# Kernel optimization log

Measured on AMD Instinct MI355X. Metric: run time of the kernel, lower is better.

## Reference

```python
"""One inference step of a hybrid autoregressive decoder trunk (DEPTH layers).

Each layer: pre-RMSNorm -> ONE combined input projection whose columns are partitioned into
  branch A: RWKV-7 time mixing (per-column token shift, data-dependent decay, delta-rule vector-valued
            state update, per-head group norm, bonus term) times a SiLU gate path
  branch B: DSA-style sparse attention: lightweight indexer I[t,s] = sum_h w[t,h] relu(q_idx[t,h].k_idx[s]),
            top-k = min(256, L/4) admissible keys gathered per query, QK-norm, shared T5 relative bias,
            GQA, times a SiLU gate path
  merge gates: per-channel sigmoid gates (one per branch)
Each branch is projected to D_MODEL, gated, summed, then one output projection and a residual add.

Inputs:
  x_prompt    (BATCH, SEQ, D_MODEL)            new sequences, positions 0..SEQ-1
  x_sample    (DEC_BATCH, DEC_SEQ, D_MODEL)    new tokens at positions PAST_LEN..PAST_LEN+DEC_SEQ-1
  cache_k     (DEPTH, N_PHYS, PAGE_SIZE, ATT_KV_HEADS, ATT_HEAD)  paged QK-normed keys
  cache_v     (DEPTH, N_PHYS, PAGE_SIZE, ATT_KV_HEADS, ATT_HEAD)  paged values
  cache_kidx  (DEPTH, N_PHYS, PAGE_SIZE, IDX_DIM)                 paged indexer keys
  state_wkv   (DEPTH, DEC_BATCH, RWKV_HEADS, RWKV_HEAD, RWKV_HEAD) RWKV-7 state [value, key]
  state_shift (DEPTH, DEC_BATCH, RWKV_COLS)    previous token row of the RWKV projected columns
  page_table  (DEC_BATCH, N_PAGES) int32, N_PAGES = PAST_LEN // PAGE_SIZE
Output tuple:
  y_prompt     (BATCH, SEQ, D_MODEL)
  y_sample     (DEC_BATCH, DEC_SEQ, D_MODEL)
  k_prompt     (DEPTH, BATCH, SEQ, ATT_KV_HEADS, ATT_HEAD)
  v_prompt     (DEPTH, BATCH, SEQ, ATT_KV_HEADS, ATT_HEAD)
  kidx_prompt  (DEPTH, BATCH, SEQ, IDX_DIM)
  wkv_prompt   (DEPTH, BATCH, RWKV_HEADS, RWKV_HEAD, RWKV_HEAD)
  shift_prompt (DEPTH, BATCH, RWKV_COLS)
  k_sample     (DEPTH, DEC_BATCH, DEC_SEQ, ATT_KV_HEADS, ATT_HEAD)
  v_sample     (DEPTH, DEC_BATCH, DEC_SEQ, ATT_KV_HEADS, ATT_HEAD)
  kidx_sample  (DEPTH, DEC_BATCH, DEC_SEQ, IDX_DIM)
  wkv_sample   (DEPTH, DEC_BATCH, RWKV_HEADS, RWKV_HEAD, RWKV_HEAD)
  shift_sample (DEPTH, DEC_BATCH, RWKV_COLS)
"""
import math
import jax, jax.numpy as jnp
from jax import lax
import numpy as np

D_MODEL = 1024
BATCH = 8
SEQ = 2048
DEPTH = 1
DEC_BATCH = 128
DEC_SEQ = 4
PAST_LEN = 2048
PAGE_SIZE = 128

RWKV_HEAD = 64
D_RWKV = D_MODEL
RWKV_HEADS = D_RWKV // RWKV_HEAD
R_DECAY = 64
R_ICL = 64
LNX_EPS = 64e-5
ATT_HEAD = 64
D_ATT = D_MODEL
ATT_HEADS = D_ATT // ATT_HEAD
ATT_KV_HEADS = 2
ATT_GROUP = ATT_HEADS // ATT_KV_HEADS
IDX_HEADS = 8
IDX_DIM = 64
TOPK_MAX = 256
QBLOCK = 128
REL_BUCKETS = 32
REL_MAX_DIST = 128
NORM_EPS = 1e-6
POOL_FACTOR = 1.25

RWKV_SIZES = (D_RWKV, D_RWKV, D_RWKV, D_RWKV, R_DECAY, R_ICL)
RWKV_COLS = sum(RWKV_SIZES)
ATT_SIZES = (D_ATT, ATT_KV_HEADS * ATT_HEAD, ATT_KV_HEADS * ATT_HEAD,
             IDX_HEADS * IDX_DIM, IDX_DIM, IDX_HEADS, D_ATT)
ATT_COLS = sum(ATT_SIZES)
GATE_SIZES = (D_MODEL, D_MODEL)
N_COLS = RWKV_COLS + ATT_COLS + sum(GATE_SIZES)


def _split(z, sizes):
    idx = np.cumsum(sizes)[:-1].tolist()
    return jnp.split(z, idx, axis=-1)


def _rmsnorm(x, g, eps):
    xf = x.astype(jnp.float32)
    y = xf * lax.rsqrt(jnp.mean(xf * xf, axis=-1, keepdims=True) + eps)
    return (y * g.astype(jnp.float32)).astype(x.dtype)


def _t5_bucket(dist):
    max_exact = REL_BUCKETS // 2
    d = jnp.maximum(dist, 0)
    df = jnp.maximum(d, 1).astype(jnp.float32)
    large = max_exact + (jnp.log(df / max_exact) / math.log(REL_MAX_DIST / max_exact)
                         * (REL_BUCKETS - max_exact)).astype(jnp.int32)
    large = jnp.minimum(large, REL_BUCKETS - 1)
    return jnp.where(d < max_exact, d, large)


def _wkv7_scan(r, w, k, v, kk, a, s0):
    def step(s, inp):
        r_t, w_t, k_t, v_t, kk_t, a_t = inp
        sa = jnp.einsum('bhij,bhj->bhi', s, -kk_t)
        s = (s * w_t[:, :, None, :] + sa[..., None] * (kk_t * a_t)[:, :, None, :]
             + v_t[..., None] * k_t[:, :, None, :])
        return s, jnp.einsum('bhij,bhj->bhi', s, r_t)
    xs = tuple(jnp.swapaxes(t, 0, 1) for t in (r, w, k, v, kk, a))
    s_T, out = lax.scan(step, s0, xs)
    return jnp.swapaxes(out, 0, 1), s_T


def _rwkv_branch(zr, shift_prev, s0, mu, w0, w2, a0, a2, k_k, k_a, r_k, lnx_g, lnx_b):
    B, T, _ = zr.shape
    f32 = jnp.float32
    prev = jnp.concatenate([shift_prev[:, None, :].astype(zr.dtype), zr[:, :-1]], axis=1)
    zs = zr + (prev - zr) * mu
    r, k, v, g, wd, ad = _split(zs, RWKV_SIZES)
    heads = lambda t: t.astype(f32).reshape(B, T, RWKV_HEADS, RWKV_HEAD)
    w_log = -jax.nn.softplus(-(w0 + jnp.tanh(wd) @ w2).astype(f32)) - 0.5
    decay = jnp.exp(-jnp.exp(w_log))
    a = jax.nn.sigmoid((a0 + ad @ a2).astype(f32))
    kk = heads(k * k_k)
    kk = kk / jnp.maximum(jnp.sqrt(jnp.sum(kk * kk, axis=-1, keepdims=True)), 1e-12)
    k_mod = heads(k.astype(f32) * (1.0 + (a - 1.0) * k_a.astype(f32)))
    r_h, v_h, a_h = heads(r), heads(v), heads(a)
    out, s_T = _wkv7_scan(r_h, heads(decay), k_mod, v_h, kk, a_h, s0.astype(f32))
    mean = jnp.mean(out, axis=-1, keepdims=True)
    var = jnp.mean(jnp.square(out - mean), axis=-1, keepdims=True)
    o = ((out - mean) * lax.rsqrt(var + LNX_EPS)).reshape(B, T, D_RWKV)
    o = o * lnx_g.astype(f32) + lnx_b.astype(f32)
    bonus = jnp.sum(r_h * k_mod * r_k.astype(f32), axis=-1, keepdims=True) * v_h
    o = (o + bonus.reshape(B, T, D_RWKV)) * jax.nn.silu(g.astype(f32))
    return o.astype(zr.dtype), s_T.astype(s0.dtype), zr[:, -1]


def _sparse_attend_block(q, qi, wi, qpos, k, v, ki, topk, rel_bias):
    B, Tq = q.shape[:2]
    L = k.shape[1]
    f32 = jnp.float32
    idx_logits = jnp.einsum('bthd,bsd->bths', qi.astype(f32), ki.astype(f32))
    score = jnp.einsum('bths,bth->bts', jax.nn.relu(idx_logits), wi.astype(f32))
    kpos = jnp.arange(L, dtype=jnp.int32)
    visible = kpos[None, :] <= qpos[:, None]
    score = jnp.where(visible[None], score, -jnp.inf)
    _, sel = lax.top_k(score, topk)
    gather = jax.vmap(lambda rows, ids: rows[ids])
    k_sel = gather(k, sel)
    v_sel = gather(v, sel)
    qg = q.reshape(B, Tq, ATT_KV_HEADS, ATT_GROUP, ATT_HEAD)
    logits = jnp.einsum('btkgd,btskd->btkgs', qg.astype(f32), k_sel.astype(f32)) * (ATT_HEAD ** -0.5)
    dist = qpos[None, :, None] - sel
    bias = rel_bias.astype(f32)[_t5_bucket(dist)]
    bias = bias.reshape(B, Tq, topk, ATT_KV_HEADS, ATT_GROUP).transpose(0, 1, 3, 4, 2)
    valid = (dist >= 0)[:, :, None, None, :]
    logits = jnp.where(valid, logits + bias, -jnp.inf)
    p = jax.nn.softmax(logits, axis=-1)
    o = jnp.einsum('btkgs,btskd->btkgd', p, v_sel.astype(f32))
    return o.reshape(B, Tq, D_ATT).astype(q.dtype)


def _attn_branch(za, k_past, v_past, ki_past, pos0, topk, qn_g, kn_g, rel_bias):
    B, T, _ = za.shape
    q, kn, vn, qi, kin, wi, g = _split(za, ATT_SIZES)
    q = _rmsnorm(q.reshape(B, T, ATT_HEADS, ATT_HEAD), qn_g, NORM_EPS)
    kn = _rmsnorm(kn.reshape(B, T, ATT_KV_HEADS, ATT_HEAD), kn_g, NORM_EPS)
    vn = vn.reshape(B, T, ATT_KV_HEADS, ATT_HEAD)
    qi = qi.reshape(B, T, IDX_HEADS, IDX_DIM) * (IDX_DIM ** -0.5)
    wi = wi * (IDX_HEADS ** -0.5)
    if k_past is None:
        k_all, v_all, ki_all = kn, vn, kin
    else:
        k_all = jnp.concatenate([k_past.astype(kn.dtype), kn], axis=1)
        v_all = jnp.concatenate([v_past.astype(vn.dtype), vn], axis=1)
        ki_all = jnp.concatenate([ki_past.astype(kin.dtype), kin], axis=1)
    blk = min(QBLOCK, T)
    nblk = T // blk
    qpos = pos0 + jnp.arange(T, dtype=jnp.int32)

    def to_blocks(t):
        return jnp.moveaxis(t.reshape(B, nblk, blk, *t.shape[2:]), 1, 0)

    def body(args):
        qb, qib, wib, pb = args
        return _sparse_attend_block(qb, qib, wib, pb, k_all, v_all, ki_all, topk, rel_bias)

    ob = lax.map(body, (to_blocks(q), to_blocks(qi), to_blocks(wi), qpos.reshape(nblk, blk)))
    o = jnp.moveaxis(ob, 0, 1).reshape(B, T, D_ATT)
    return o * jax.nn.silu(g), kn, vn, kin


def _layer(x, shift_prev, s0, k_past, v_past, ki_past, pos0, topk,
           norm_g, w_in, mu, w0, w2, a0, a2, k_k, k_a, r_k, lnx_g, lnx_b,
           qn_g, kn_g, rel_bias, w_pa, w_pb, w_out):
    xn = _rmsnorm(x, norm_g, NORM_EPS)
    z = xn @ w_in
    zr, za, zg = _split(z, (RWKV_COLS, ATT_COLS, sum(GATE_SIZES)))
    oa, s_T, last = _rwkv_branch(zr, shift_prev, s0, mu, w0, w2, a0, a2, k_k, k_a, r_k, lnx_g, lnx_b)
    ob, kn, vn, kin = _attn_branch(za, k_past, v_past, ki_past, pos0, topk, qn_g, kn_g, rel_bias)
    ga, gb = _split(zg, GATE_SIZES)
    merged = jax.nn.sigmoid(ga) * (oa @ w_pa) + jax.nn.sigmoid(gb) * (ob @ w_pb)
    return x + merged @ w_out, (kn, vn, kin, s_T, last)


def setup_inputs(seed: int = 0) -> dict:
    key = jax.random.key(seed)
    ks = jax.random.split(key, 32)
    f32 = jnp.float32
    n_pages = PAST_LEN // PAGE_SIZE
    n_phys = int(math.ceil(POOL_FACTOR * DEC_BATCH * n_pages))
    nrm = lambda k, shape, s: jax.random.normal(k, shape, f32) * s
    x_prompt = nrm(ks[0], (BATCH, SEQ, D_MODEL), 1.0)
    x_sample = nrm(ks[1], (DEC_BATCH, DEC_SEQ, D_MODEL), 1.0)
    cache_k = nrm(ks[2], (DEPTH, n_phys, PAGE_SIZE, ATT_KV_HEADS, ATT_HEAD), 1.0)
    cache_v = nrm(ks[3], (DEPTH, n_phys, PAGE_SIZE, ATT_KV_HEADS, ATT_HEAD), 1.0)
    cache_kidx = nrm(ks[4], (DEPTH, n_phys, PAGE_SIZE, IDX_DIM), 1.0)
    state_wkv = nrm(ks[5], (DEPTH, DEC_BATCH, RWKV_HEADS, RWKV_HEAD, RWKV_HEAD), 0.3)
    state_shift = nrm(ks[6], (DEPTH, DEC_BATCH, RWKV_COLS), 1.0)
    page_table = jax.random.permutation(ks[7], n_phys)[:DEC_BATCH * n_pages]
    page_table = page_table.reshape(DEC_BATCH, n_pages).astype(jnp.int32)
    norm_g = 1.0 + nrm(ks[8], (DEPTH, D_MODEL), 0.02)
    w_in = nrm(ks[9], (DEPTH, D_MODEL, N_COLS), D_MODEL ** -0.5)
    shift_mu = jax.random.uniform(ks[10], (DEPTH, RWKV_COLS), f32, 0.1, 0.9)
    w0 = jax.random.uniform(ks[11], (DEPTH, D_RWKV), f32, -5.0, 1.0)
    w2 = nrm(ks[12], (DEPTH, R_DECAY, D_RWKV), 0.1 * R_DECAY ** -0.5)
    a0 = nrm(ks[13], (DEPTH, D_RWKV), 0.1)
    a2 = nrm(ks[14], (DEPTH, R_ICL, D_RWKV), 0.5 * R_ICL ** -0.5)
    k_k = 0.85 + nrm(ks[15], (DEPTH, D_RWKV), 0.02)
    k_a = 1.0 + nrm(ks[16], (DEPTH, D_RWKV), 0.02)
    r_k = nrm(ks[17], (DEPTH, RWKV_HEADS, RWKV_HEAD), 0.1)
    lnx_g = 1.0 + nrm(ks[18], (DEPTH, D_RWKV), 0.02)
    lnx_b = nrm(ks[19], (DEPTH, D_RWKV), 0.02)
    q_norm_g = 1.0 + nrm(ks[20], (DEPTH, ATT_HEAD), 0.02)
    k_norm_g = 1.0 + nrm(ks[21], (DEPTH, ATT_HEAD), 0.02)
    rel_bias = nrm(ks[22], (REL_BUCKETS, ATT_HEADS), 0.5)
    w_pa = nrm(ks[23], (DEPTH, D_RWKV, D_MODEL), D_RWKV ** -0.5)
    w_pb = nrm(ks[24], (DEPTH, D_ATT, D_MODEL), D_ATT ** -0.5)
    w_out = nrm(ks[25], (DEPTH, D_MODEL, D_MODEL), D_MODEL ** -0.5)
    return {'x_prompt': x_prompt, 'x_sample': x_sample, 'cache_k': cache_k, 'cache_v': cache_v,
            'cache_kidx': cache_kidx, 'state_wkv': state_wkv, 'state_shift': state_shift,
            'page_table': page_table, 'norm_g': norm_g, 'w_in': w_in, 'shift_mu': shift_mu,
            'w0': w0, 'w2': w2, 'a0': a0, 'a2': a2, 'k_k': k_k, 'k_a': k_a, 'r_k': r_k,
            'lnx_g': lnx_g, 'lnx_b': lnx_b, 'q_norm_g': q_norm_g, 'k_norm_g': k_norm_g,
            'rel_bias': rel_bias, 'w_pa': w_pa, 'w_pb': w_pb, 'w_out': w_out}


def reference(x_prompt, x_sample, cache_k, cache_v, cache_kidx, state_wkv, state_shift, page_table,
              norm_g, w_in, shift_mu, w0, w2, a0, a2, k_k, k_a, r_k, lnx_g, lnx_b,
              q_norm_g, k_norm_g, rel_bias, w_pa, w_pb, w_out):
    bsz, seq = x_prompt.shape[0], x_prompt.shape[1]
    dec_bsz, dec_seq = x_sample.shape[0], x_sample.shape[1]
    past_len = page_table.shape[1] * cache_k.shape[2]
    topk_p = min(TOPK_MAX, seq // 4)
    topk_s = min(TOPK_MAX, (past_len + dec_seq) // 4)
    zero_shift = jnp.zeros((bsz, RWKV_COLS), x_prompt.dtype)
    zero_wkv = jnp.zeros((bsz, RWKV_HEADS, RWKV_HEAD, RWKV_HEAD), x_prompt.dtype)
    hp, hs = x_prompt, x_sample
    outs_p, outs_s = [], []
    for l in range(DEPTH):
        params = (norm_g[l], w_in[l], shift_mu[l], w0[l], w2[l], a0[l], a2[l], k_k[l], k_a[l], r_k[l],
                  lnx_g[l], lnx_b[l], q_norm_g[l], k_norm_g[l], rel_bias, w_pa[l], w_pb[l], w_out[l])
        hp, st_p = _layer(hp, zero_shift, zero_wkv, None, None, None, 0, topk_p, *params)
        gather_past = lambda pool: pool[l][page_table].reshape(dec_bsz, past_len, *pool.shape[3:])
        hs, st_s = _layer(hs, state_shift[l], state_wkv[l], gather_past(cache_k), gather_past(cache_v),
                          gather_past(cache_kidx), past_len, topk_s, *params)
        outs_p.append(st_p)
        outs_s.append(st_s)
    stk = lambda outs, i: jnp.stack([o[i] for o in outs], axis=0)
    return (hp, hs,
            stk(outs_p, 0), stk(outs_p, 1), stk(outs_p, 2), stk(outs_p, 3), stk(outs_p, 4),
            stk(outs_s, 0), stk(outs_s, 1), stk(outs_s, 2), stk(outs_s, 3), stk(outs_s, 4))
```

## Files before the change

kernel.hip:

```cpp
#include <hip/hip_runtime.h>
#include <cstdio>
#include <cstdint>

#ifndef MK_N_LAUNCHES
#define MK_N_LAUNCHES 1
#endif
#define PROBE_DUP -1
#define PROBE_SUB 15
#define PROBE_SKIPD 0
#define PROBE_PRE2 0
#define PROBE_SEQ2 0
#define PROBE_AT 0
#define PROBE_CH 0
#define PROBE_SKIPA 0
#define PROBE_SA 0
#define PROBE_SKIPC 0
#define REPS(k) (PROBE_DUP == (k) ? 2 : 1)

__device__ __forceinline__ int lane_now() { int l; asm volatile("v_mbcnt_lo_u32_b32 %0, -1, 0\n\tv_mbcnt_hi_u32_b32 %0, -1, %0" : "=v"(l)); return l; }
namespace pg8 {
#define PG8_LAS __attribute__((address_space(3)))
typedef unsigned short bf16_t;
typedef short bf16x8 __attribute__((ext_vector_type(8)));
typedef float f32x4 __attribute__((ext_vector_type(4)));
typedef unsigned u32x4 __attribute__((ext_vector_type(4)));
constexpr int BM = 256, BK = 64, HALF = 128, HTB = HALF * BK * 2  , STAGE_BYTES = 8 * HTB, NXCD = 8, WGM = 8;

__host__ __device__ __forceinline__ int lds_byte(int r, int c) { const int st = (r >> 4) * 2 + (c >> 5), rr = r & 15, cc = c & 31, ob = rr * 64 + cc * 2; return st * 1024 + (ob ^ (((ob >> 9) & 1) << 5)); }
__host__ __device__ __forceinline__ void stage_rc(int b, int& R, int& C) { const int st = b / 1024, sb = b % 1024, swz = sb ^ (((sb >> 9) & 1) << 5); R = (st >> 1) * 16 + swz / 64; C = (st & 1) * 32 + (swz % 64) / 2; }
__host__ __device__ __forceinline__ int perm32(int rho) { const int n = rho >> 4, i = rho & 15; return 8 * (i >> 2) + 4 * n + (i & 3); }

struct Unit { int pm, pn, half; };
struct Gemm { const bf16_t* A; const bf16_t* Bt; int M, N, K, lda, ldb; const bf16_t* A2; const bf16_t* Bt2; };

struct StaticOrder {
    int nM, nN, nwg, G, c;
    __host__ __device__ void init(int M, int N, int G_, int c_) { nM = M / BM; nN = N / BM; nwg = nM * nN; G = G_; c = c_; }
    __host__ __device__ bool next(int i, Unit& u) const {
        const long L = (long)i * G + c; if (L >= nwg) return false;
        int wgid = (int)L; { const int q = nwg / NXCD, r = nwg % NXCD, xcd = wgid % NXCD, off = wgid / NXCD; wgid = (xcd < r ? xcd * (q + 1) : r * (q + 1) + (xcd - r) * q) + off; }
        const int nig = WGM * nN, gid = wgid / nig, fm = gid * WGM, gsz = (nM - fm) < WGM ? (nM - fm) : WGM;
        u.pm = fm + ((wgid % nig) % gsz); u.pn = (wgid % nig) / gsz; u.half = 0; return true;
    }
    __device__ __forceinline__ void a_ready(const Unit&) const {}
    __device__ __forceinline__ void done(const Unit&) const {}
};
struct OneUnit {
    int pm, pn;
    __host__ __device__ bool next(int i, Unit& u) const { if (i != 0) return false; u.pm = pm; u.pn = pn; u.half = 0; return true; }
    __device__ __forceinline__ void a_ready(const Unit&) const {}
    __device__ __forceinline__ void done(const Unit&) const {}
};
struct TwoHalfOrder : StaticOrder {
    __host__ __device__ bool next(int i, Unit& u) const { if (!StaticOrder::next(i >> 1, u)) return false; u.half = i & 1; return true; }
};

__device__ __forceinline__ unsigned cvt_pk_bf16(float lo, float hi) { unsigned r; asm volatile("v_cvt_pk_bf16_f32 %0, %1, %2" : "=v"(r) : "v"(lo), "v"(hi)); return r; }

template <class Epi, class Sched>
__device__ __forceinline__ void gemm_phase(PG8_LAS unsigned char* lds, const Gemm g, const Sched& S, const Epi& E, int wave_) {
    const int wid = wave_, lane = lane_now(), tid = wid * 64 + lane,
              wr = wid >> 2, wc = wid & 3, fr = lane & 15, fq = lane >> 4;
    const int K = g.K, nt = K / BK;
    unsigned voffA[2], voffB[2];
#pragma unroll
    for (int i = 0; i < 2; ++i) { int R, C; stage_rc(tid * 16 + i * 8192, R, C); const int Rb = Epi::PERM ? ((R & ~31) + perm32(R & 31)) : R;
        voffA[i] = (unsigned)(R * g.lda + C) * 2u; voffB[i] = (unsigned)(Rb * g.ldb + C) * 2u; }
    const size_t kstep = (size_t)(BK * 2);
    const size_t hstepA = (size_t)HALF * g.lda * 2, hstepB = (size_t)HALF * g.ldb * 2;
    const size_t tstepA = 2 * hstepA, tstepB = 2 * hstepB;
    const unsigned ldsw = (unsigned)wid * 1024u;
    const int aoff = lds_byte(wr * 64 + fr, fq * 8), boff = lds_byte(wc * 32 + fr, fq * 8);
#define PG8_SA(b, h) (((b) * 2 + (h)) * HTB)
#define PG8_SB(b, h) ((4 + (b) * 2 + (h)) * HTB)
#define PG8_STAGE(bufoff, gbase, voff) do { _Pragma("unroll") for (int _i = 0; _i < 2; ++_i) \
        __builtin_amdgcn_global_load_lds((const unsigned*)((const char*)(gbase) + (voff)[_i]), (PG8_LAS unsigned*)(lds + (bufoff) + ldsw + _i * 8192), 16, 0, 0); } while (0)
#define PG8_LDA(dst, b, h) do { _Pragma("unroll") for (int m = 0; m < 4; ++m) _Pragma("unroll") for (int k = 0; k < 2; ++k) dst[m][k] = *(const PG8_LAS bf16x8*)(lds + PG8_SA(b, h) + aoff + m * 2048 + k * 1024); } while (0)
#define PG8_LDB(dst, b, h) do { _Pragma("unroll") for (int n = 0; n < 2; ++n) _Pragma("unroll") for (int k = 0; k < 2; ++k) dst[n][k] = *(const PG8_LAS bf16x8*)(lds + PG8_SB(b, h) + boff + n * 2048 + k * 1024); } while (0)
#define PG8_MMA(ai, bj, At, Bt) do { __builtin_amdgcn_s_setprio(1); _Pragma("unroll") for (int m = 0; m < 4; ++m) _Pragma("unroll") for (int n = 0; n < 2; ++n) _Pragma("unroll") for (int k = 0; k < 2; ++k) \
        acc[ai][bj][m][n] = __builtin_amdgcn_mfma_f32_16x16x32_bf16(Bt[n][k], At[m][k], acc[ai][bj][m][n], 0, 0, 0); __builtin_amdgcn_s_setprio(0); } while (0)
#define PG8_WAIT_V(n) asm volatile("s_waitcnt vmcnt(" #n ")" ::: "memory")
#define PG8_WAIT_L(n) asm volatile("s_waitcnt lgkmcnt(" #n ")" ::: "memory")
#define PG8_BAR __builtin_amdgcn_s_barrier()
#define PG8_SCHED __builtin_amdgcn_sched_barrier(0)
    Unit cur, nxt; int ui = 0;
    if (!S.next(0, cur)) return;
    f32x4 acc[2][2][4][2];
#pragma unroll
    for (int a = 0; a < 2; ++a)
#pragma unroll
        for (int b = 0; b < 2; ++b)
#pragma unroll
            for (int m = 0; m < 4; ++m)
#pragma unroll
                for (int n = 0; n < 2; ++n) acc[a][b][m][n] = (f32x4){0.f, 0.f, 0.f, 0.f};
    bf16x8 At[4][2], B0[2][2], B1[2][2];
    const char* cA = (const char*)(cur.half ? g.A2 : g.A) + (size_t)cur.pm * tstepA; const char* cB = (const char*)(cur.half ? g.Bt2 : g.Bt) + (size_t)cur.pn * tstepB;
    S.a_ready(cur);
    PG8_STAGE(PG8_SB(0, 0), cB, voffB); PG8_STAGE(PG8_SA(0, 0), cA, voffA); PG8_STAGE(PG8_SB(0, 1), cB + hstepB, voffB); PG8_STAGE(PG8_SA(0, 1), cA + hstepA, voffA);
    if (wr == 1) PG8_BAR;
    PG8_WAIT_V(4); PG8_BAR;
    PG8_STAGE(PG8_SB(1, 0), cB + kstep, voffB); PG8_STAGE(PG8_SA(1, 0), cA + kstep, voffA); PG8_STAGE(PG8_SB(1, 1), cB + hstepB + kstep, voffB);
    PG8_WAIT_V(6); PG8_BAR;
    for (;;) {
        const bool has_next = S.next(ui + 1, nxt);
        const char* nA = has_next ? (const char*)(nxt.half ? g.A2 : g.A) + (size_t)nxt.pm * tstepA : cA; const char* nB = has_next ? (const char*)(nxt.half ? g.Bt2 : g.Bt) + (size_t)nxt.pn * tstepB : cB;
        for (int t = 0; t < nt; t += 2) {
            const bool last = (t == nt - 2);
            const char* a1 = cA + (size_t)(t + 1) * kstep;
            const char* a2 = last ? nA : cA + (size_t)(t + 2) * kstep; const char* b2 = last ? nB : cB + (size_t)(t + 2) * kstep;
            const char* a3 = a2 + kstep; const char* b3 = b2 + kstep;
            if (last && has_next) S.a_ready(nxt);
            PG8_LDB(B0, 0, 0); PG8_SCHED; PG8_LDA(At, 0, 0); PG8_STAGE(PG8_SA(1, 1), a1 + hstepA, voffA);
            PG8_WAIT_L(8); PG8_BAR; PG8_WAIT_L(0); PG8_MMA(0, 0, At, B0); PG8_BAR; PG8_SCHED;
            PG8_LDB(B1, 0, 1); PG8_STAGE(PG8_SB(0, 0), b2, voffB);
            PG8_BAR; PG8_WAIT_L(0); PG8_MMA(0, 1, At, B1); PG8_BAR;
            PG8_LDA(At, 0, 1); PG8_STAGE(PG8_SA(0, 0), a2, voffA);
            PG8_BAR; PG8_WAIT_L(0); PG8_MMA(1, 0, At, B0); PG8_BAR; PG8_SCHED;
            PG8_STAGE(PG8_SB(0, 1), b2 + hstepB, voffB);
            PG8_WAIT_V(6); PG8_BAR; PG8_MMA(1, 1, At, B1); PG8_BAR;
            PG8_LDB(B0, 1, 0); PG8_SCHED; PG8_LDA(At, 1, 0); PG8_STAGE(PG8_SA(0, 1), a2 + hstepA, voffA);
            PG8_WAIT_L(8); PG8_BAR; PG8_WAIT_L(0); PG8_MMA(0, 0, At, B0); PG8_BAR; PG8_SCHED;
            PG8_LDB(B1, 1, 1); PG8_STAGE(PG8_SB(1, 0), b3, voffB);
            PG8_BAR; PG8_WAIT_L(0); PG8_MMA(0, 1, At, B1); PG8_BAR;
            PG8_LDA(At, 1, 1); PG8_STAGE(PG8_SA(1, 0), a3, voffA);
            PG8_BAR; PG8_WAIT_L(0); PG8_MMA(1, 0, At, B0); PG8_BAR; PG8_SCHED;
            PG8_STAGE(PG8_SB(1, 1), b3 + hstepB, voffB);
            PG8_WAIT_V(6); PG8_BAR; PG8_MMA(1, 1, At, B1); PG8_BAR;
        }
        E(acc, cur, wr, wc, fr, fq); S.done(cur);
        if (!has_next) break;
        if (!(Epi::MID && cur.half == 0))
#pragma unroll
        for (int a = 0; a < 2; ++a)
#pragma unroll
            for (int b = 0; b < 2; ++b)
#pragma unroll
                for (int m = 0; m < 4; ++m)
#pragma unroll
                    for (int n = 0; n < 2; ++n) acc[a][b][m][n] = (f32x4){0.f, 0.f, 0.f, 0.f};
        cur = nxt; cA = nA; cB = nB; ++ui;
    }
    PG8_WAIT_V(0);
    if (wr == 0) PG8_BAR;
    PG8_BAR;
#undef PG8_SA
#undef PG8_SB
#undef PG8_STAGE
#undef PG8_LDA
#undef PG8_LDB
#undef PG8_MMA
#undef PG8_WAIT_V
#undef PG8_WAIT_L
#undef PG8_BAR
#undef PG8_SCHED
}
}

constexpr int D = 1024, NB = 8, SEQ = 2048, DB = 128, DS = 4, PAST = 2048, PAGE = 128, NPAGES = 16;
constexpr int MP = NB * SEQ;
constexpr int MS = DB * DS;
constexpr int M = MP + MS;
constexpr int NCOLS = 9160, NZ = 9216;
constexpr int RW_COLS = 4224;
constexpr int C_R = 0, C_K = 1024, C_V = 2048, C_G = 3072, C_WD = 4096, C_AD = 4160;
constexpr int C_Q = 4224, C_AK = 5248, C_AV = 5376, C_QI = 5504, C_KI = 6016, C_AG = 6080, C_GA = 7104, C_GB = 8128, C_WI = 9152;
constexpr int TOPK = 256;
constexpr float NORM_EPS = 1e-6f, LNX_EPS = 64e-5f;

constexpr size_t O_Y = 0;
constexpr size_t O_KP = (size_t)M * D;
constexpr size_t O_VP = O_KP + (size_t)MP * 128;
constexpr size_t O_KIP = O_VP + (size_t)MP * 128;
constexpr size_t O_WKVP = O_KIP + (size_t)MP * 64;
constexpr size_t O_SHP = O_WKVP + (size_t)NB * 16 * 64 * 64;
constexpr size_t O_KS = O_SHP + (size_t)NB * RW_COLS;
constexpr size_t O_VS = O_KS + (size_t)MS * 128;
constexpr size_t O_KIS = O_VS + (size_t)MS * 128;
constexpr size_t O_WKVS = O_KIS + (size_t)MS * 64;
constexpr size_t O_SHS = O_WKVS + (size_t)DB * 16 * 64 * 64;
constexpr size_t O_END = O_SHS + (size_t)DB * RW_COLS;
static_assert(O_END == 32195584, "output size");

constexpr size_t MiB = 1u << 20;
constexpr size_t WS_CTL = 0, CTL_ZERO_BYTES = 64 * 1024;
constexpr size_t WS_WIN = 2 * MiB;
constexpr size_t WS_WPAB = 20 * MiB;
constexpr size_t WS_WOUT = 24 * MiB;
constexpr size_t WS_W2T = 26 * MiB;
constexpr size_t WS_A2T = 26 * MiB + 128 * 1024;
constexpr size_t WS_XN = 32 * MiB;
constexpr size_t WS_Z = 66 * MiB;
constexpr size_t WS_KN = 364 * MiB;
constexpr size_t WS_OAB = 370 * MiB;
constexpr size_t WS_T1 = 436 * MiB;
constexpr size_t WS_MG = 502 * MiB;
constexpr size_t WS_VN = 536 * MiB;
constexpr size_t WS_KIN = 542 * MiB;
constexpr size_t WS_END = 546 * MiB;
constexpr int CW_TMO = 0, CW_QUEUE = 64, CW_BAR = 4096;
static_assert((CW_BAR + 2 * 3456) * 4 <= (int)CTL_ZERO_BYTES, "control words inside the zeroed region");

constexpr int RING_OFF = 0, RING_BYTES = 131072;
constexpr int SROW = 2068;
constexpr int L_S = 0;
constexpr int L_SEL = 132352;
constexpr int L_CNT = L_SEL + 8192;
constexpr int L_HIST = L_CNT + 64;
constexpr int LDS_BYTES = 160 * 1024;
constexpr int L_MISC = LDS_BYTES - 128;
constexpr int L_LUT = L_MISC - 2112;
constexpr int L_BIAS = L_LUT - 2048;
constexpr int L_M0 = L_BIAS - 64;
static_assert(L_HIST + 16 * 1040 <= L_M0, "LDS map");
constexpr int TC = 16;
#define GAS __attribute__((address_space(1)))
#define LAS __attribute__((address_space(3)))
typedef unsigned short bf16;
typedef unsigned v4u __attribute__((ext_vector_type(4)));
typedef unsigned v2u __attribute__((ext_vector_type(2)));
typedef float f32x4 __attribute__((ext_vector_type(4)));
typedef float f32x2 __attribute__((ext_vector_type(2)));
typedef short bf16x8 __attribute__((ext_vector_type(8)));
typedef short s16x4 __attribute__((ext_vector_type(4)));
typedef GAS unsigned gu32;
#define RLX_AGENT __ATOMIC_RELAXED, __HIP_MEMORY_SCOPE_AGENT
#define LDS_WAIT() asm volatile("s_waitcnt lgkmcnt(0)" ::: "memory")
#define VM_WAIT() asm volatile("s_waitcnt vmcnt(0)" ::: "memory")
typedef __bf16 bf16x2_t __attribute__((ext_vector_type(2)));
__device__ __forceinline__ unsigned pk2(float lo, float hi) { const f32x2 v = {lo, hi}; return __builtin_bit_cast(unsigned, __builtin_convertvector(v, bf16x2_t)); }
__device__ __forceinline__ unsigned f2bf(float f) { return pk2(f, 0.f) & 0xffffu; }
__device__ __forceinline__ float bf_lo(unsigned w) { return __builtin_bit_cast(float, w << 16); }
__device__ __forceinline__ float bf_hi(unsigned w) { return __builtin_bit_cast(float, w & 0xffff0000u); }
__device__ __forceinline__ float bf1(bf16 h) { return __builtin_bit_cast(float, (unsigned)h << 16); }
__device__ __forceinline__ float sigmoidf_(float x) { return __builtin_amdgcn_rcpf(1.0f + __expf(-x)); }

#define XB_TMO      128
#define XB_XCNT(j)  (256  + 64 * (j))
#define XB_XSUB(j)  (1280 + 64 * (j))
#define XB_XGEN(j)  (2304 + 64 * (j))
#define XB_TOP      3328
#define XB_TOPGEN   3392
#define XCD_BAR_WORDS 3456
#define XB_SPIN_CAP (1u << 22)
__device__ __forceinline__ unsigned xb_ld(unsigned* p)              { return __hip_atomic_load(p, __ATOMIC_RELAXED, __HIP_MEMORY_SCOPE_AGENT); }
__device__ __forceinline__ unsigned xb_add(unsigned* p, unsigned v) { return __hip_atomic_fetch_add(p, v, __ATOMIC_RELAXED, __HIP_MEMORY_SCOPE_AGENT); }
__device__ __forceinline__ unsigned xb_xcc_id() { return (unsigned)__builtin_amdgcn_s_getreg((3 << 11) | 20) & 0xFu; }
#define XB_SPIN(cond, bar) do { unsigned _sp = 0; while (cond) { __builtin_amdgcn_s_sleep(1); \
    if ((++_sp & 255u) == 0u) { if (xb_ld(&(bar)[XB_TMO])) break; if (_sp > XB_SPIN_CAP) { atomicAdd(&(bar)[XB_TMO], 1u); break; } } } } while (0)
struct XcdBarrier { unsigned* bar; unsigned x; volatile LAS unsigned* st; int wave; };
__device__ __forceinline__ XcdBarrier xcd_barrier_post(unsigned* bar, volatile LAS unsigned* st, int wave) {
    XcdBarrier b; b.bar = bar; b.x = xb_xcc_id(); b.st = st; b.wave = wave;
    if (wave == 0 && lane_now() == 0) (void)xb_add(&bar[XB_XCNT(b.x)], 1u);
    return b;
}
__device__ __forceinline__ void xcd_barrier_complete(unsigned* bar, unsigned x, unsigned& nloc, unsigned& nx) {
    const unsigned G = gridDim.x * gridDim.y * gridDim.z;
    unsigned sum, cnt, mine, sp = 0u;
    for (;;) {
        sum = 0u; cnt = 0u; mine = 0u;
#pragma unroll
        for (unsigned j = 0; j < 16; ++j) { const unsigned c = xb_ld(&bar[XB_XCNT(j)]); sum += c; cnt += (c > 0u) ? 1u : 0u; mine = (j == x) ? c : mine; }
        if (sum == G) break;
        __builtin_amdgcn_s_sleep(1);
        if ((++sp & 255u) == 0u) { if (xb_ld(&bar[XB_TMO])) break; if (sp > XB_SPIN_CAP) { atomicAdd(&bar[XB_TMO], 1u); break; } }
    }
    nloc = mine > 0u ? mine : 1u; nx = cnt > 0u ? cnt : 1u;
}
template <bool FENCE = true, bool ACQ = true>
__device__ __forceinline__ void xcd_barrier(const XcdBarrier& b) {
    asm volatile("s_waitcnt vmcnt(0)" ::: "memory");
    __syncthreads();
    if (b.wave == 0 && lane_now() == 0) {
        unsigned* bar = b.bar;
        __builtin_amdgcn_s_waitcnt(0);
        unsigned nloc = b.st[0], nx = b.st[1];
        if (nloc == 0u) { xcd_barrier_complete(bar, b.x, nloc, nx); b.st[0] = nloc; b.st[1] = nx; }
        const unsigned old = xb_add(&bar[XB_XSUB(b.x)], 1u);
        const unsigned gen = old / nloc;
        if (old + 1u == (gen + 1u) * nloc) {
            if (FENCE) __builtin_amdgcn_fence(__ATOMIC_RELEASE, "agent");
            asm volatile("s_waitcnt vmcnt(0)" ::: "memory");
            const unsigned og = xb_add(&bar[XB_TOP], 1u);
            const unsigned tg = og / nx;
            if (og + 1u == (tg + 1u) * nx) xb_add(&bar[XB_TOPGEN], 1u);
            else XB_SPIN(xb_ld(&bar[XB_TOPGEN]) == tg, bar);
            if (ACQ) __builtin_amdgcn_fence(__ATOMIC_ACQUIRE, "agent"); else asm volatile("" ::: "memory");
            xb_add(&bar[XB_XGEN(b.x)], 1u);
            asm volatile("s_waitcnt vmcnt(0)" ::: "memory");
        } else {
            XB_SPIN(xb_ld(&bar[XB_XGEN(b.x)]) == gen, bar);
            if (ACQ) __builtin_amdgcn_fence(__ATOMIC_ACQUIRE, "agent"); else asm volatile("" ::: "memory");
            asm volatile("s_waitcnt vmcnt(0)" ::: "memory");
        }
    }
    __syncthreads();
}

constexpr int NWAVES = 8;
struct Args { const float* in[26]; float* out; unsigned char* ws; int ph_lo, ph_hi, li, pad; };
enum { I_XP = 0, I_XS, I_CK, I_CV, I_CKI, I_SWKV, I_SSH, I_PT, I_NG, I_WIN, I_MU, I_W0, I_W2, I_A0, I_A2, I_KK, I_KA, I_RK, I_LG, I_LB, I_QG, I_KG, I_RB, I_WPA, I_WPB, I_WOUT };

struct Frame {
    LAS unsigned char* lds;
    volatile LAS unsigned* MISC;
    gu32* ctl;
    int wave, vcu, G;
};
#define FTID(F_) ((F_).wave * 64 + lane_now())
#define FLANE() lane_now()

__device__ __forceinline__ float wave_sum(float v) {
#pragma unroll
    for (int o = 1; o < 64; o <<= 1) v += __shfl_xor(v, o);
    return v;
}

__device__ __forceinline__ int win_src_col(int n) { return n < C_AG ? n : (n < C_WI ? n + 8 : (n < NCOLS ? n - C_WI + 6080 : -1)); }
__device__ __forceinline__ void p0_transpose_item(const float* W, int ldw, bool remap, bf16* WT, int ldd, int dcol0, int nblk, LAS float* scr, int item, int lane) {
    const int kb = item / nblk, nb = item % nblk, k0 = 64 * kb, n0 = 32 * nb;
    const int nsrc = remap ? win_src_col(n0 + (lane & 31)) : n0 + (lane & 31);
    const float* wp = W + (size_t)(k0 + (lane >> 5)) * ldw + (nsrc < 0 ? 0 : nsrc);
    float wv[32];
#pragma unroll
    for (int i = 0; i < 32; ++i) { wv[i] = wp[(size_t)(2 * i) * ldw]; }
#pragma unroll
    for (int i = 0; i < 32; ++i) { const int kk = 2 * i + (lane >> 5); scr[kk * 33 + (lane & 31)] = nsrc >= 0 ? wv[i] : 0.f; }
    LDS_WAIT(); asm volatile("" ::: "memory");
    const int c = lane & 7;
#pragma unroll
    for (int j = 0; j < 4; ++j) { const int n = (lane >> 3) + 8 * j; const LAS float* s = scr + (8 * c) * 33 + n;
        v4u o; o.x = pk2(s[0 * 33], s[1 * 33]); o.y = pk2(s[2 * 33], s[3 * 33]); o.z = pk2(s[4 * 33], s[5 * 33]); o.w = pk2(s[6 * 33], s[7 * 33]);
        *(GAS v4u*)(WT + (size_t)(n0 + n) * ldd + dcol0 + k0 + 8 * c) = o; }
    LDS_WAIT(); asm volatile("" ::: "memory");
}
__device__ __forceinline__ void p0_prologue(Frame& F, const Args& a) {
    const int lane0 = FLANE();
    LAS float* scr = (LAS float*)(F.lds + RING_OFF + F.wave * 16384);
    const int gw = F.vcu * NWAVES + F.wave, NGW = F.G * NWAVES;
    unsigned char* ws = a.ws;
    constexpr int I_IN = (D / 64) * (NZ / 32), I_SQ = (D / 64) * (D / 32), I_LR = (D / 32);
    constexpr int NITEMS = I_IN + 3 * I_SQ + 2 * I_LR;
    for (int it = gw; it < NITEMS; it += NGW) {
        int r = it;
        if (r < I_IN) { p0_transpose_item(a.in[I_WIN], NCOLS, true, (bf16*)(ws + WS_WIN), D, 0, NZ / 32, scr, r, lane0); continue; } r -= I_IN;
        if (r < I_SQ) { p0_transpose_item(a.in[I_WPA], D, false, (bf16*)(ws + WS_WPAB), 2 * D, 0, D / 32, scr, r, lane0); continue; } r -= I_SQ;
        if (r < I_SQ) { p0_transpose_item(a.in[I_WPB], D, false, (bf16*)(ws + WS_WPAB), 2 * D, D, D / 32, scr, r, lane0); continue; } r -= I_SQ;
        if (r < I_SQ) { p0_transpose_item(a.in[I_WOUT], D, false, (bf16*)(ws + WS_WOUT), D, 0, D / 32, scr, r, lane0); continue; } r -= I_SQ;
        if (r < I_LR) { p0_transpose_item(a.in[I_W2], D, false, (bf16*)(ws + WS_W2T), 64, 0, D / 32, scr, r, lane0); continue; } r -= I_LR;
        p0_transpose_item(a.in[I_A2], D, false, (bf16*)(ws + WS_A2T), 64, 0, D / 32, scr, r, lane0);
    }
    const GAS f32x4* g4 = (const GAS f32x4*)a.in[I_NG] + lane0;
    f32x4 gv[4];
#pragma unroll
    for (int j = 0; j < 4; ++j) gv[j] = g4[64 * j];
    for (int m0 = gw; m0 < M; m0 += 4 * NGW) {
        f32x4 v[4][4];
#pragma unroll
        for (int k = 0; k < 4; ++k) { const int m = m0 + k * NGW;
            if (m < M) { const float* xrow = m < MP ? a.in[I_XP] + (size_t)m * D : a.in[I_XS] + (size_t)(m - MP) * D; const GAS f32x4* xr = (const GAS f32x4*)xrow + lane0;
#pragma unroll
                for (int j = 0; j < 4; ++j) v[k][j] = xr[64 * j]; } }
#pragma unroll
        for (int k = 0; k < 4; ++k) { const int m = m0 + k * NGW;
            if (m < M) {
                float s = 0.f;
#pragma unroll
                for (int j = 0; j < 4; ++j) s += (v[k][j].x * v[k][j].x + v[k][j].y * v[k][j].y) + (v[k][j].z * v[k][j].z + v[k][j].w * v[k][j].w);
                const float rs = 1.f / sqrtf(wave_sum(s) * (1.f / D) + NORM_EPS);
                GAS unsigned long long* o8 = (GAS unsigned long long*)((bf16*)(ws + WS_XN) + (size_t)m * D) + lane0;
#pragma unroll
                for (int j = 0; j < 4; ++j) { const f32x4 y = v[k][j] * rs * gv[j]; o8[64 * j] = (unsigned long long)pk2(y.x, y.y) | ((unsigned long long)pk2(y.z, y.w) << 32); }
            } }
    }
}

#define ST_AGENT32(p_, v_) __hip_atomic_store((unsigned*)(p_), __builtin_bit_cast(unsigned, (v_)), __ATOMIC_RELAXED, __HIP_MEMORY_SCOPE_AGENT)
#define ST_AGENT64(p_, v_) __hip_atomic_store((unsigned long long*)(p_), __builtin_bit_cast(unsigned long long, (v_)), __ATOMIC_RELAXED, __HIP_MEMORY_SCOPE_AGENT)
#define ST_AGENT128(p_, v_) asm volatile("global_store_dwordx4 %0, %1, off sc1\n\ts_nop 1" :: "v"(p_), "v"(v_) : "memory")

template <bool WT>
struct EpiZT {
    static constexpr bool PERM = true, MID = false;
    bf16* O;
    __device__ __forceinline__ void operator()(const f32x4 (&acc)[2][2][4][2], const pg8::Unit& u, int wr, int wc, int fr, int fq) const {
        const int row0 = u.pm * 256 + wr * 64 + fr, col0 = u.pn * 256 + wc * 32 + 8 * fq;
#pragma unroll
        for (int ai = 0; ai < 2; ++ai)
#pragma unroll
            for (int m = 0; m < 4; ++m) { bf16* rowp = O + (size_t)(row0 + ai * 128 + m * 16) * NZ + col0;
#pragma unroll
                for (int bj = 0; bj < 2; ++bj) { f32x4 v0 = acc[ai][bj][m][0], v1 = acc[ai][bj][m][1];
                    const int cb = u.pn * 256 + bj * 128 + wc * 32;
                    if (cb >= C_GA && cb < C_WI) {
#pragma unroll
                        for (int e = 0; e < 4; ++e) { v0[e] = sigmoidf_(v0[e]); v1[e] = sigmoidf_(v1[e]); } }
                    v4u w; w.x = pg8::cvt_pk_bf16(v0[0], v0[1]); w.y = pg8::cvt_pk_bf16(v0[2], v0[3]); w.z = pg8::cvt_pk_bf16(v1[0], v1[1]); w.w = pg8::cvt_pk_bf16(v1[2], v1[3]);
                    if (WT) ST_AGENT128(rowp + bj * 128, w); else *(v4u*)(rowp + bj * 128) = w; } }
    }
};
typedef EpiZT<false> EpiZ;
struct EpiMerge {
    static constexpr bool PERM = true, MID = true;
    const bf16* Zb; bf16* O;
    __device__ __forceinline__ void operator()(f32x4 (&acc)[2][2][4][2], const pg8::Unit& u, int wr, int wc, int fr, int fq) const {
        const int row0 = u.pm * 256 + wr * 64 + fr, col0 = u.pn * 256 + wc * 32 + 8 * fq;
        if (u.half == 0) {
#pragma unroll
            for (int ai = 0; ai < 2; ++ai)
#pragma unroll
                for (int m = 0; m < 4; ++m) { const bf16* zr = Zb + (size_t)(row0 + ai * 128 + m * 16) * NZ + col0;
#pragma unroll
                    for (int bj = 0; bj < 2; ++bj) { const v4u ga = *(const v4u*)(zr + C_GA + bj * 128), gb = *(const v4u*)(zr + C_GB + bj * 128);
#define RT_(a_, b_) ((a_) * __builtin_amdgcn_rcpf(b_))
                        f32x4& v0 = acc[ai][bj][m][0]; f32x4& v1 = acc[ai][bj][m][1];
                        v0[0] *= RT_(bf_lo(ga.x), bf_lo(gb.x)); v0[1] *= RT_(bf_hi(ga.x), bf_hi(gb.x)); v0[2] *= RT_(bf_lo(ga.y), bf_lo(gb.y)); v0[3] *= RT_(bf_hi(ga.y), bf_hi(gb.y));
                        v1[0] *= RT_(bf_lo(ga.z), bf_lo(gb.z)); v1[1] *= RT_(bf_hi(ga.z), bf_hi(gb.z)); v1[2] *= RT_(bf_lo(ga.w), bf_lo(gb.w)); v1[3] *= RT_(bf_hi(ga.w), bf_hi(gb.w));
#undef RT_
                    } }
        } else {
#pragma unroll
            for (int ai = 0; ai < 2; ++ai)
#pragma unroll
                for (int m = 0; m < 4; ++m) { const size_t row = (size_t)(row0 + ai * 128 + m * 16);
#pragma unroll
                    for (int bj = 0; bj < 2; ++bj) { const v4u gz = *(const v4u*)(Zb + row * NZ + C_GB + col0 + bj * 128);
                        const f32x4 v0 = acc[ai][bj][m][0], v1 = acc[ai][bj][m][1];
                        v4u w; w.x = pg8::cvt_pk_bf16(v0[0] * bf_lo(gz.x), v0[1] * bf_hi(gz.x)); w.y = pg8::cvt_pk_bf16(v0[2] * bf_lo(gz.y), v0[3] * bf_hi(gz.y));
                        w.z = pg8::cvt_pk_bf16(v1[0] * bf_lo(gz.z), v1[1] * bf_hi(gz.z)); w.w = pg8::cvt_pk_bf16(v1[2] * bf_lo(gz.w), v1[3] * bf_hi(gz.w));
                        *(v4u*)(O + row * D + col0 + bj * 128) = w; } }
        }
    }
};
struct EpiOut {
    static constexpr bool PERM = false, MID = false;
    const float* xp; const float* xs; float* Y;
    __device__ __forceinline__ void operator()(const f32x4 (&acc)[2][2][4][2], const pg8::Unit& u, int wr, int wc, int fr, int fq) const {
        const int row0 = u.pm * 256 + wr * 64 + fr, col0 = u.pn * 256 + wc * 32 + 4 * fq;
        const float* xb = u.pm < MP / 256 ? xp : xs - (size_t)MP * D;
#pragma unroll
        for (int ai = 0; ai < 2; ++ai)
#pragma unroll
            for (int m = 0; m < 4; ++m) { const size_t off = (size_t)(row0 + ai * 128 + m * 16) * D + col0;
#pragma unroll
                for (int bj = 0; bj < 2; ++bj)
#pragma unroll
                    for (int n = 0; n < 2; ++n) { const f32x4 xv = *(const f32x4*)(xb + off + bj * 128 + n * 16); *(f32x4*)(Y + off + bj * 128 + n * 16) = xv + acc[ai][bj][m][n]; } }
    }
};

__device__ __forceinline__ void p2_rows(const Args& a, int mbeg, int mend, int rbeg, int rend, int gw, int NGW, int lane) {
    const bf16* Z = (const bf16*)(a.ws + WS_Z); bf16* KN = (bf16*)(a.ws + WS_KN); bf16* VN = (bf16*)(a.ws + WS_VN); bf16* KIN = (bf16*)(a.ws + WS_KIN);
    const float kg0 = a.in[I_KG][(lane & 31) * 2], kg1 = a.in[I_KG][(lane & 31) * 2 + 1];
    for (int m0 = mbeg + gw; m0 < mend; m0 += 9 * NGW) {
        unsigned kw4[9], vw4[9]; bf16 ki4[9];
#pragma unroll
        for (int k = 0; k < 9; ++k) { const int m = m0 + k * NGW;
            if (m < mend) { const bf16* zr = Z + (size_t)m * NZ; kw4[k] = *(const unsigned*)(zr + C_AK + 2 * lane); vw4[k] = *(const unsigned*)(zr + C_AV + 2 * lane); ki4[k] = zr[C_KI + lane]; } }
#pragma unroll
        for (int k = 0; k < 9; ++k) { const int m = m0 + k * NGW;
            if (m < mend) {
                float* ok = m < MP ? a.out + O_KP + (size_t)m * 128 : a.out + O_KS + (size_t)(m - MP) * 128;
                float* ov = m < MP ? a.out + O_VP + (size_t)m * 128 : a.out + O_VS + (size_t)(m - MP) * 128;
                float* oi = m < MP ? a.out + O_KIP + (size_t)m * 64 : a.out + O_KIS + (size_t)(m - MP) * 64;
                const float k0 = bf_lo(kw4[k]), k1 = bf_hi(kw4[k]);
                float s = k0 * k0 + k1 * k1;
#pragma unroll
                for (int o = 1; o < 32; o <<= 1) s += __shfl_xor(s, o);
                const float rs = 1.f / sqrtf(s * (1.f / 64.f) + NORM_EPS);
                const float y0 = k0 * rs * kg0, y1 = k1 * rs * kg1;
                ST_AGENT64(ok + 2 * lane, ((f32x2){y0, y1}));
                ST_AGENT32(KN + (size_t)m * 128 + 2 * lane, pk2(y0, y1));
                ST_AGENT64(ov + 2 * lane, ((f32x2){bf_lo(vw4[k]), bf_hi(vw4[k])}));
                ST_AGENT32(VN + (size_t)m * 128 + 2 * lane, vw4[k]);
                ST_AGENT32(oi + lane, bf1(ki4[k])); __hip_atomic_store((unsigned short*)(KIN + (size_t)m * 64 + lane), (unsigned short)ki4[k], __ATOMIC_RELAXED, __HIP_MEMORY_SCOPE_AGENT);
            } }
    }
    for (int r = rbeg + gw; r < rend; r += NGW) {
        const size_t m = r < NB ? (size_t)r * SEQ + SEQ - 1 : (size_t)MP + (size_t)(r - NB) * DS + DS - 1;
        const bf16* zr = Z + m * NZ; float* os = r < NB ? a.out + O_SHP + (size_t)r * RW_COLS : a.out + O_SHS + (size_t)(r - NB) * RW_COLS;
        unsigned w[33];
#pragma unroll
        for (int i = 0; i < 33; ++i) w[i] = *(const unsigned*)(zr + 2 * lane + 128 * i);
#pragma unroll
        for (int i = 0; i < 33; ++i) *(f32x2*)(os + 2 * lane + 128 * i) = (f32x2){bf_lo(w[i]), bf_hi(w[i])};
    }
}

#define DPP_ADD(x, ctrl) (x) += __builtin_bit_cast(float, __builtin_amdgcn_mov_dpp(__builtin_bit_cast(int, (x)), (ctrl), 0xF, 0xF, true))
__device__ __forceinline__ float sum8(float x) { DPP_ADD(x, 0xB1); DPP_ADD(x, 0x4E); DPP_ADD(x, 0x141); return x; }
__device__ __forceinline__ float half_sum(float v) {
#pragma unroll
    for (int o = 1; o < 32; o <<= 1) v += __shfl_xor(v, o);
    return v;
}

__device__ __forceinline__ float wsum(float x) {
    DPP_ADD(x, 0xB1); DPP_ADD(x, 0x4E); DPP_ADD(x, 0x141); DPP_ADD(x, 0x140);
    const int xi = __builtin_bit_cast(int, x);
    return (__builtin_bit_cast(float, __builtin_amdgcn_readlane(xi, 0)) + __builtin_bit_cast(float, __builtin_amdgcn_readlane(xi, 16)))
         + (__builtin_bit_cast(float, __builtin_amdgcn_readlane(xi, 32)) + __builtin_bit_cast(float, __builtin_amdgcn_readlane(xi, 48)));
}
__device__ __forceinline__ float fast_tanh(float x) { const float e = __expf(2.f * x); return 1.f - 2.f * __builtin_amdgcn_rcpf(e + 1.f); }

__device__ __forceinline__ bf16x8 pack8(const f32x4 lo, const f32x4 hi) {
    v4u w; w.x = pk2(lo[0], lo[1]); w.y = pk2(lo[2], lo[3]); w.z = pk2(hi[0], hi[1]); w.w = pk2(hi[2], hi[3]); return __builtin_bit_cast(bf16x8, w);
}
__device__ __forceinline__ unsigned sortable(float x) { const unsigned b = __builtin_bit_cast(unsigned, x); return b ^ ((b >> 31) ? 0xFFFFFFFFu : 0x80000000u); }
constexpr int PA = 136, PS = 160, PY = 72;
constexpr int CR_A = 0, CR_B = 16 * PA, CR_P = 32 * PA, CR_YO = CR_P  , CR_BN = CR_YO + 64 * PY, CR_KS = CR_BN + 16 * PS, CR_VS = CR_KS + 16 * PS, CR_GC = CR_VS + 16 * PS, CR_BYTES = CR_GC + 256;
constexpr int LC_CS = 8 * CR_BYTES, LC_XS = LC_CS + 13 * 256, CS_SAMPLE = 11 * 256;
static_assert(CR_BYTES == 16896 && LC_XS + 16384 <= L_M0 && LC_CS + 8 * CS_SAMPLE <= L_M0, "chain LDS map");
enum { CS_MU = 0  , CS_KK = 6, CS_KA = 7, CS_RK = 8, CS_W0 = 9, CS_A0 = 10, CS_LG = 11, CS_LB = 12 };

__device__ __forceinline__ float rowsum16(float x) { DPP_ADD(x, 0xB1); DPP_ADD(x, 0x4E); DPP_ADD(x, 0x141); DPP_ADD(x, 0x140); return x; }
__device__ __forceinline__ f32x4 up4(v2u w) { return (f32x4){bf_lo(w.x), bf_hi(w.x), bf_lo(w.y), bf_hi(w.y)}; }
__device__ __forceinline__ v2u dn4(f32x4 v) { v2u w; w.x = pk2(v[0], v[1]); w.y = pk2(v[2], v[3]); return w; }
__device__ __forceinline__ bf16x8 pk4z(f32x4 v) { v4u w; w.x = pk2(v[0], v[1]); w.y = pk2(v[2], v[3]); w.z = 0u; w.w = 0u; return __builtin_bit_cast(bf16x8, w); }
__device__ __forceinline__ bf16x8 cat8(v2u lo, v2u hi) { v4u w; w.x = lo.x; w.y = lo.y; w.z = hi.x; w.w = hi.y; return __builtin_bit_cast(bf16x8, w); }
__device__ __forceinline__ f32x4 exp4(f32x4 v) { return (f32x4){__expf(v[0]), __expf(v[1]), __expf(v[2]), __expf(v[3])}; }
__device__ __forceinline__ f32x4 sig4(f32x4 v) { return (f32x4){sigmoidf_(v[0]), sigmoidf_(v[1]), sigmoidf_(v[2]), sigmoidf_(v[3])}; }
#define MFMA16(A_, B_, C_) __builtin_amdgcn_mfma_f32_16x16x32_bf16((A_), (B_), (C_), 0, 0, 0)
#define ZERO4 ((f32x4){0.f, 0.f, 0.f, 0.f})

__device__ __forceinline__ void wkv_load_raw(v2u (&raw)[5][6], const bf16* Z, size_t row0, int T, int tc0, int h, bool sample, const float* shift_row, int fr, int fq) {
    const int segcol[6] = {C_R + h * 64, C_K + h * 64, C_V + h * 64, C_G + h * 64, C_WD, C_AD};
#pragma unroll
    for (int k = 0; k < 5; ++k) { int tg = tc0 + 4 * fq + k - 1; const bool first = tg < 0; tg = tg < 0 ? 0 : (tg >= T ? T - 1 : tg); const bf16* zr = Z + (row0 + tg) * NZ + 4 * fr;
#pragma unroll
        for (int s = 0; s < 6; ++s) {
            if (first) { if (sample) { const f32x4 x = *(const f32x4*)(shift_row + segcol[s] + 4 * fr); raw[k][s] = dn4(x); } else raw[k][s] = (v2u){0u, 0u}; }
            else raw[k][s] = *(const v2u*)(zr + segcol[s]); } }
}

template <bool GLOBALW>
__device__ __forceinline__ void wkv_pre(LAS unsigned char* R, const LAS float* CS, const LAS unsigned char* W2l, const LAS unsigned char* A2l, const bf16* W2g, const bf16* A2g, const v2u (&raw)[5][6], int tvalid, v2u (&vkp)[4], v2u (&gkp)[4], float (&bon)[4], int fr, int fq) {
    f32x4 zk[4];
    {
        f32x4 mu[6];
#pragma unroll
        for (int s = 0; s < 6; ++s) mu[s] = *(const LAS f32x4*)(CS + (CS_MU + s) * 64 + 4 * fr);
#pragma unroll
        for (int r = 0; r < 4; ++r) {
            f32x4 z[6];
#pragma unroll
            for (int s = 0; s < 6; ++s) { const f32x4 cur = up4(raw[r + 1][s]), prv = up4(raw[r][s]); z[s] = cur + (prv - cur) * mu[s]; }
            zk[r] = z[1]; vkp[r] = dn4(z[2]); gkp[r] = dn4(z[3]);
            *(LAS f32x2*)(R + CR_KS + (4 * fq + r) * PS + 8 * fr) = (f32x2){z[0][0], z[0][1]}; *(LAS f32x2*)(R + CR_VS + (4 * fq + r) * PS + 8 * fr) = (f32x2){z[0][2], z[0][3]};
            const f32x4 zw = {fast_tanh(z[4][0]), fast_tanh(z[4][1]), fast_tanh(z[4][2]), fast_tanh(z[4][3])};
            *(LAS v2u*)(R + CR_A + (4 * fq + r) * PA + 8 * fr) = dn4(zw); *(LAS v2u*)(R + CR_B + (4 * fq + r) * PA + 8 * fr) = dn4(z[5]);
        }
#pragma unroll
        for (int r = 0; r < 4; ++r) asm volatile("" : "+v"(zk[r]), "+v"(vkp[r]), "+v"(gkp[r]));
    }
    f32x4 lw[4], av[4];
    {
        const bf16x8 Aw0 = *(const LAS bf16x8*)(R + CR_A + fr * PA + fq * 16), Aw1 = *(const LAS bf16x8*)(R + CR_A + fr * PA + 64 + fq * 16);
        const bf16x8 Aa0 = *(const LAS bf16x8*)(R + CR_B + fr * PA + fq * 16), Aa1 = *(const LAS bf16x8*)(R + CR_B + fr * PA + 64 + fq * 16);
        f32x4 cw[4], ca[4];
#pragma unroll
        for (int nt = 0; nt < 4; ++nt) {
            bf16x8 Bw0, Bw1, Ba0, Ba1;
            if (GLOBALW) { const bf16* w2 = W2g + (size_t)(4 * fr + nt) * 64 + fq * 8; const bf16* a2 = A2g + (size_t)(4 * fr + nt) * 64 + fq * 8;
                Bw0 = *(const bf16x8*)w2; Bw1 = *(const bf16x8*)(w2 + 32); Ba0 = *(const bf16x8*)a2; Ba1 = *(const bf16x8*)(a2 + 32); }
            else { const LAS unsigned char* w2 = W2l + (4 * fr + nt) * 128; const LAS unsigned char* a2 = A2l + (4 * fr + nt) * 128;
                Bw0 = *(const LAS bf16x8*)(w2 + 16 * (fq ^ (fr & 7))); Bw1 = *(const LAS bf16x8*)(w2 + 16 * ((4 + fq) ^ (fr & 7)));
                Ba0 = *(const LAS bf16x8*)(a2 + 16 * (fq ^ (fr & 7))); Ba1 = *(const LAS bf16x8*)(a2 + 16 * ((4 + fq) ^ (fr & 7))); }
            cw[nt] = MFMA16(Aw0, Bw0, ZERO4); cw[nt] = MFMA16(Aw1, Bw1, cw[nt]);
            ca[nt] = MFMA16(Aa0, Ba0, ZERO4); ca[nt] = MFMA16(Aa1, Ba1, ca[nt]);
        }
        const f32x4 w0 = *(const LAS f32x4*)(CS + CS_W0 * 64 + 4 * fr), a0 = *(const LAS f32x4*)(CS + CS_A0 * 64 + 4 * fr);
#pragma unroll
        for (int r = 0; r < 4; ++r) { const f32x4 dw = {cw[0][r], cw[1][r], cw[2][r], cw[3][r]}, da = {ca[0][r], ca[1][r], ca[2][r], ca[3][r]};
            lw[r] = sig4(w0 + dw) * (-0.6065306597f); av[r] = sig4(a0 + da); }
    }
    f32x4 cl[4];
    {
#pragma unroll
        for (int r = 0; r < 4; ++r) if (4 * fq + r >= tvalid) lw[r] = ZERO4;
        f32x4 c[4]; c[0] = lw[0]; c[1] = c[0] + lw[1]; c[2] = c[1] + lw[2]; c[3] = c[2] + lw[3];
        f32x4 e = ZERO4;
#pragma unroll
        for (int j = 0; j < 4; ++j) { const float t1 = __shfl_up(c[3][j], 16), t2 = __shfl_up(c[3][j], 32), t3 = __shfl_up(c[3][j], 48); e[j] = (fq >= 1 ? t1 : 0.f) + (fq >= 2 ? t2 : 0.f) + (fq >= 3 ? t3 : 0.f); }
#pragma unroll
        for (int r = 0; r < 4; ++r) cl[r] = c[r] + e;
        if (fq == 3) *(LAS f32x4*)(R + CR_GC + 16 * fr) = exp4(cl[3]);
    }
    {
        const f32x4 kkc = *(const LAS f32x4*)(CS + CS_KK * 64 + 4 * fr), kac = *(const LAS f32x4*)(CS + CS_KA * 64 + 4 * fr), rkc = *(const LAS f32x4*)(CS + CS_RK * 64 + 4 * fr);
#pragma unroll
        for (int r = 0; r < 4; ++r) {
            const bool ok = 4 * fq + r < tvalid;
            const f32x4 kk = zk[r] * kkc; const float ss = rowsum16((kk[0] * kk[0] + kk[1] * kk[1]) + (kk[2] * kk[2] + kk[3] * kk[3]));
            const float rn = ok ? __builtin_amdgcn_rcpf(fmaxf(__builtin_amdgcn_sqrtf(ss), 1e-12f)) : 0.f;
            const f32x4 kkn = kk * rn;
            const f32x4 km = ok ? zk[r] * ((av[r] - 1.f) * kac + 1.f) : ZERO4;
            const f32x2 zlo = *(const LAS f32x2*)(R + CR_KS + (4 * fq + r) * PS + 8 * fr), zhi = *(const LAS f32x2*)(R + CR_VS + (4 * fq + r) * PS + 8 * fr);
            const f32x4 rr = ok ? (f32x4){zlo.x, zlo.y, zhi.x, zhi.y} : ZERO4;
            const f32x4 bt = rr * km * rkc; bon[r] = rowsum16((bt[0] + bt[1]) + (bt[2] + bt[3]));
            const f32x4 gi = exp4(-cl[r]);
            const f32x4 Amv = exp4(cl[r] - lw[r]) * kkn, Vmv = ok ? up4(vkp[r]) : ZERO4;
            const f32x4 Bmv = kkn * av[r] * gi, Kmv = km * gi, Pmv = exp4(cl[r]) * rr;
            *(LAS v2u*)(R + CR_A + (4 * fq + r) * PA + 8 * fr) = dn4(Amv); *(LAS v2u*)(R + CR_B + (4 * fq + r) * PA + 8 * fr) = dn4(Bmv); *(LAS v2u*)(R + CR_P + (4 * fq + r) * PA + 8 * fr) = dn4(Pmv);
            *(LAS v2u*)(R + CR_BN + (4 * fq + r) * PS + 8 * fr) = dn4(-Bmv); *(LAS v2u*)(R + CR_KS + (4 * fq + r) * PS + 8 * fr) = dn4(Kmv); *(LAS v2u*)(R + CR_VS + (4 * fq + r) * PS + 8 * fr) = dn4(Vmv);
        }
    }
    f32x4 G, Lm, G2, H1, H2;
    {
        const bf16x8 fA0 = *(const LAS bf16x8*)(R + CR_A + fr * PA + fq * 16), fA1 = *(const LAS bf16x8*)(R + CR_A + fr * PA + 64 + fq * 16);
        const bf16x8 fB0 = *(const LAS bf16x8*)(R + CR_B + fr * PA + fq * 16), fB1 = *(const LAS bf16x8*)(R + CR_B + fr * PA + 64 + fq * 16);
        const bf16x8 fK0 = *(const LAS bf16x8*)(R + CR_KS + fr * PS + fq * 16), fK1 = *(const LAS bf16x8*)(R + CR_KS + fr * PS + 64 + fq * 16);
        const bf16x8 fP0 = *(const LAS bf16x8*)(R + CR_P + fr * PA + fq * 16), fP1 = *(const LAS bf16x8*)(R + CR_P + fr * PA + 64 + fq * 16);
        G = MFMA16(fB0, fA0, ZERO4); G = MFMA16(fB1, fA1, G);
        Lm = MFMA16(fA0, fB0, ZERO4); Lm = MFMA16(fA1, fB1, Lm);
        G2 = MFMA16(fK0, fA0, ZERO4); G2 = MFMA16(fK1, fA1, G2);
        H1 = MFMA16(fB0, fP0, ZERO4); H1 = MFMA16(fB1, fP1, H1);
        H2 = MFMA16(fK0, fP0, ZERO4); H2 = MFMA16(fK1, fP1, H2);
#pragma unroll
        for (int r = 0; r < 4; ++r) { const int s = 4 * fq + r, t = fr;
            G[r] = s < t ? G[r] : 0.f; Lm[r] = s > t ? Lm[r] : 0.f; G2[r] = s < t ? G2[r] : 0.f; H1[r] = s <= t ? H1[r] : 0.f; H2[r] = s <= t ? H2[r] : 0.f; }
    }
    f32x4 Tm;
    {
        f32x4 Id;
#pragma unroll
        for (int r = 0; r < 4; ++r) Id[r] = (4 * fq + r == fr) ? 1.f : 0.f;
        const f32x4 Gs = MFMA16(pk4z(Lm), pk4z(G), ZERO4), Ls = MFMA16(pk4z(G), pk4z(Lm), ZERO4);
        const f32x4 Gq = MFMA16(pk4z(Ls), pk4z(Gs), ZERO4), Lq = MFMA16(pk4z(Gs), pk4z(Ls), ZERO4);
        const f32x4 Go = MFMA16(pk4z(Lq), pk4z(Gq), ZERO4);
        const f32x4 M1 = MFMA16(pk4z(Id + Lq), pk4z(Id + Go), ZERO4);
        const f32x4 M2 = MFMA16(pk4z(Id + Ls), pk4z(M1), ZERO4);
        Tm = MFMA16(pk4z(Id - Lm), pk4z(M2), ZERO4);
    }
    {
        const bf16x8 aT = pk4z(Tm), aG2 = pk4z(G2), aH1n = pk4z(-H1), aH2 = pk4z(H2);
        f32x4 Am[4], Pm[4], Vm[4];
#pragma unroll
        for (int r = 0; r < 4; ++r) { Am[r] = up4(*(const LAS v2u*)(R + CR_A + (4 * fq + r) * PA + 8 * fr)); Pm[r] = up4(*(const LAS v2u*)(R + CR_P + (4 * fq + r) * PA + 8 * fr)); Vm[r] = (4 * fq + r < tvalid) ? up4(vkp[r]) : ZERO4; }
        asm volatile("" ::: "memory");
#pragma unroll
        for (int nt = 0; nt < 4; ++nt) {
            const f32x4 amc = {Am[0][nt], Am[1][nt], Am[2][nt], Am[3][nt]}, vmc = {Vm[0][nt], Vm[1][nt], Vm[2][nt], Vm[3][nt]}, pmc = {Pm[0][nt], Pm[1][nt], Pm[2][nt], Pm[3][nt]};
            const f32x4 At = MFMA16(aT, pk4z(amc), ZERO4);
            const f32x4 Q = MFMA16(aG2, pk4z(vmc), ZERO4);
            const f32x4 Yt = MFMA16(aT, pk4z(Q), ZERO4);
            const f32x4 Pt = MFMA16(aH1n, pk4z(At), pmc);
            f32x4 Ol = MFMA16(aH2, pk4z(vmc), ZERO4); Ol = MFMA16(aH1n, pk4z(Yt), Ol);
#pragma unroll
            for (int r = 0; r < 4; ++r) {
                *(LAS unsigned short*)(R + CR_A + (4 * fq + r) * PA + (4 * fr + nt) * 2) = (unsigned short)f2bf(At[r]);
                *(LAS unsigned short*)(R + CR_B + (4 * fq + r) * PA + (4 * fr + nt) * 2) = (unsigned short)f2bf(Pt[r]); }
            *(LAS v2u*)(R + CR_YO + (4 * fr + nt) * PY + 8 * fq) = dn4(Yt); *(LAS v2u*)(R + CR_YO + (4 * fr + nt) * PY + 32 + 8 * fq) = dn4(Ol);
        }
    }
}

struct SeqOps { bf16x8 At0, At1, Pt0, Pt1; v2u yv, ov, vt; };
__device__ __forceinline__ v2u tr_read(const LAS unsigned char* p) { return __builtin_bit_cast(v2u, __builtin_amdgcn_ds_read_tr16_b64_v4i16((LAS s16x4*)p)); }
__device__ __forceinline__ void wkv_seq_load(const LAS unsigned char* R, SeqOps& o, int cb, int fr, int fq) {
    const int ic = 16 * cb + fr;
    const LAS unsigned char* ar = R + CR_A + fr * PA + 8 * fq; const LAS unsigned char* pr = R + CR_B + fr * PA + 8 * fq;
    o.At0 = cat8(*(const LAS v2u*)ar, *(const LAS v2u*)(ar + 32)); o.At1 = cat8(*(const LAS v2u*)(ar + 64), *(const LAS v2u*)(ar + 96));
    o.Pt0 = cat8(*(const LAS v2u*)pr, *(const LAS v2u*)(pr + 32)); o.Pt1 = cat8(*(const LAS v2u*)(pr + 64), *(const LAS v2u*)(pr + 96));
    const LAS unsigned char* yo = R + CR_YO + ic * PY;
    o.yv = *(const LAS v2u*)(yo + 8 * fq); o.ov = *(const LAS v2u*)(yo + 32 + 8 * fq);
    o.vt = tr_read(R + CR_VS + (4 * fq + (fr >> 2)) * PS + (16 * cb + 4 * (fr & 3)) * 2);
}
__device__ __forceinline__ void wkv_seq_step(LAS unsigned char* R, const SeqOps& o, f32x4 (&X)[4], int cb, int fr, int fq) {
    f32x4 gc[4]; bf16x8 Aj[4];
    const LAS unsigned char* trb = R + (4 * fq + (fr >> 2)) * PS + 4 * (fr & 3) * 2;
#pragma unroll
    for (int jt = 0; jt < 4; ++jt) { Aj[jt] = cat8(tr_read(trb + CR_BN + 32 * jt), tr_read(trb + CR_KS + 32 * jt)); gc[jt] = *(const LAS f32x4*)(R + CR_GC + (16 * jt + 4 * fq) * 4); }
    const bf16x8 Bx0 = pack8(X[0], X[1]), Bx1 = pack8(X[2], X[3]);
    const f32x4 U0 = MFMA16(o.At0, Bx0, up4(o.yv)), U1 = MFMA16(o.At1, Bx1, ZERO4);
    f32x4 O = MFMA16(o.Pt0, Bx0, up4(o.ov)); O = MFMA16(o.Pt1, Bx1, O);
    const bf16x8 Bu = cat8(dn4(U0 + U1), o.vt);
#pragma unroll
    for (int jt = 0; jt < 4; ++jt) X[jt] = MFMA16(Aj[jt], Bu, X[jt]) * gc[jt];
    *(LAS v2u*)(R + CR_YO + (16 * cb + fr) * PY + 8 * fq) = dn4(O);
}
__device__ __forceinline__ void wkv_seq(LAS unsigned char* R, f32x4 (&X)[4], int cb, int fr, int fq) { SeqOps o; wkv_seq_load(R, o, cb, fr, fq); asm volatile("" ::: "memory"); wkv_seq_step(R, o, X, cb, fr, fq); }

__device__ __forceinline__ void wkv_post(const LAS unsigned char* R, const f32x4 lg, const f32x4 lb, const v2u (&vkp)[4], const v2u (&gkp)[4], const float (&bon)[4], int tvalid, bf16* oab_row0, int fr, int fq) {
    f32x4 o[4];
#pragma unroll
    for (int nt = 0; nt < 4; ++nt) { const f32x4 c = up4(*(const LAS v2u*)(R + CR_YO + (4 * fr + nt) * PY + 8 * fq)); o[0][nt] = c[0]; o[1][nt] = c[1]; o[2][nt] = c[2]; o[3][nt] = c[3]; }
#pragma unroll
    for (int r = 0; r < 4; ++r) {
        const float mean = rowsum16((o[r][0] + o[r][1]) + (o[r][2] + o[r][3])) * (1.f / 64.f); const f32x4 d = o[r] - mean;
        const float var = rowsum16((d[0] * d[0] + d[1] * d[1]) + (d[2] * d[2] + d[3] * d[3])) * (1.f / 64.f);
        const f32x4 gv = up4(gkp[r]);
        f32x4 y = d * __builtin_amdgcn_rsqf(var + LNX_EPS) * lg + lb + up4(vkp[r]) * bon[r];
        y = y * gv * sig4(gv);
        if (4 * fq + r < tvalid) *(v2u*)(oab_row0 + (size_t)(4 * fq + r) * (2 * D) + 4 * fr) = dn4(y);
    }
}

__device__ __forceinline__ void wkv_consts(LAS float* CS, const Args& a, int h, int tid, int nthreads, int nrows) {
    const int segcol[6] = {C_R + h * 64, C_K + h * 64, C_V + h * 64, C_G + h * 64, C_WD, C_AD};
    for (int e = tid; e < nrows * 64; e += nthreads) { const int row = e >> 6, c = e & 63; float v;
        if (row < 6) v = a.in[I_MU][segcol[row] + c];
        else { const float* src = row == CS_KK ? a.in[I_KK] : row == CS_KA ? a.in[I_KA] : row == CS_RK ? a.in[I_RK] : row == CS_W0 ? a.in[I_W0] : row == CS_A0 ? a.in[I_A0] : row == CS_LG ? a.in[I_LG] : a.in[I_LB]; v = src[h * 64 + c]; }
        CS[e] = v; }
}

__device__ __forceinline__ void wkv_consts_wave(LAS float* CS, const Args& a, int h, int lane) {
    const int segcol[6] = {C_R + h * 64, C_K + h * 64, C_V + h * 64, C_G + h * 64, C_WD, C_AD};
    float v[11];
#pragma unroll
    for (int i = 0; i < 6; ++i) v[i] = a.in[I_MU][segcol[i] + lane];
    v[CS_KK] = a.in[I_KK][h * 64 + lane]; v[CS_KA] = a.in[I_KA][h * 64 + lane]; v[CS_RK] = a.in[I_RK][h * 64 + lane]; v[CS_W0] = a.in[I_W0][h * 64 + lane]; v[CS_A0] = a.in[I_A0][h * 64 + lane];
#pragma unroll
    for (int i = 0; i < 11; ++i) CS[i * 64 + lane] = v[i];
}

__device__ __forceinline__ void chain_item(Frame& F, const Args& a, int b, int h, int rep) {
    int tidv = FTID(F); asm volatile("" : "+v"(tidv));
    const int tid = tidv, lane = tidv & 63, wave = __builtin_amdgcn_readfirstlane(tidv >> 6), fr = lane & 15, fq = lane >> 4;
    const bf16* Z = (const bf16*)(a.ws + WS_Z); bf16* OAB = (bf16*)(a.ws + WS_OAB);
    const size_t row0 = (size_t)b * SEQ;
    LAS unsigned char* L = F.lds; LAS float* CS = (LAS float*)(L + LC_CS); LAS unsigned char* R = L + wave * CR_BYTES;
    wkv_consts(CS, a, h, tid, NWAVES * 64, 13);
    v2u raw[5][6];
    wkv_load_raw(raw, Z, row0, SEQ, wave * 16, h, false, nullptr, fr, fq);
    if (wave < 4) { LAS f32x4* xs = (LAS f32x4*)(L + LC_XS + wave * 4096) + lane;
#pragma unroll
        for (int jt = 0; jt < 4; ++jt) xs[64 * jt] = ZERO4; }
    __syncthreads();
    for (int grp = 0; grp < SEQ / (16 * NWAVES); ++grp) {
        const int c = grp * NWAVES + wave;
        v2u vk[4], gk[4]; float bon[4];
        int lg_ = lane; asm volatile("" : "+v"(lg_)); const int frg = lg_ & 15, fqg = lg_ >> 4;
        unsigned lb = (unsigned)(size_t)L; asm volatile("" : "+s"(lb));
        LAS unsigned char* Lg = (LAS unsigned char*)(size_t)lb; const LAS float* CSg = (const LAS float*)(Lg + LC_CS); LAS unsigned char* Rg = Lg + wave * CR_BYTES;
        unsigned long long wp_ = (unsigned long long)(size_t)((const bf16*)(a.ws + WS_W2T) + (size_t)h * 64 * 64); asm volatile("" : "+s"(wp_));
        const bf16* w2g = (const bf16*)(size_t)wp_;
        if (!((PROBE_CH & 1) && rep == 1)) wkv_pre<true>(Rg, CSg, nullptr, nullptr, w2g, w2g + (WS_A2T - WS_W2T) / 2, raw, 16, vk, gk, bon, frg, fqg);
        else { for (int r_ = 0; r_ < 4; ++r_) { vk[r_] = raw[r_][0]; gk[r_] = raw[r_][1]; bon[r_] = 0.f; } }
        asm volatile("" ::: "memory");
        if (grp + 1 < SEQ / (16 * NWAVES)) wkv_load_raw(raw, Z, row0, SEQ, (c + NWAVES) * 16, h, false, nullptr, frg, fqg);
        LDS_WAIT(); __builtin_amdgcn_s_barrier(); asm volatile("" ::: "memory");
        if (wave < 4) {
            LAS f32x4* xs = (LAS f32x4*)(Lg + LC_XS + wave * 4096) + lg_;
            f32x4 X[4];
#pragma unroll
            for (int jt = 0; jt < 4; ++jt) X[jt] = xs[64 * jt];
            if (!((PROBE_CH & 2) && rep == 1)) {
                SeqOps oa, ob;
                wkv_seq_load(Lg, oa, wave, frg, fqg);
#pragma unroll 1
                for (int cc = 0; cc < NWAVES; cc += 2) {
                    wkv_seq_load(Lg + (cc + 1) * CR_BYTES, ob, wave, frg, fqg);
                    wkv_seq_step(Lg + cc * CR_BYTES, oa, X, wave, frg, fqg);
                    if (cc + 2 < NWAVES) wkv_seq_load(Lg + (cc + 2) * CR_BYTES, oa, wave, frg, fqg);
                    wkv_seq_step(Lg + (cc + 1) * CR_BYTES, ob, X, wave, frg, fqg);
                }
            }
#pragma unroll
            for (int jt = 0; jt < 4; ++jt) xs[64 * jt] = X[jt];
        }
        LDS_WAIT(); __builtin_amdgcn_s_barrier(); asm volatile("" ::: "memory");
        if (!((PROBE_CH & 4) && rep == 1)) wkv_post(Rg, *(const LAS f32x4*)(CSg + CS_LG * 64 + 4 * frg), *(const LAS f32x4*)(CSg + CS_LB * 64 + 4 * frg), vk, gk, bon, (PROBE_CH && rep == 1) ? 0 : 16, OAB + (row0 + (size_t)c * 16) * (2 * D) + h * 64, frg, fqg);
    }
    if (wave < 4 && !(PROBE_CH && rep == 1)) { float* st = a.out + O_WKVP + ((size_t)(b * 16 + h) * 64 + 16 * wave + fr) * 64 + 4 * fq; const LAS f32x4* xs = (const LAS f32x4*)(L + LC_XS + wave * 4096) + lane;
#pragma unroll
        for (int jt = 0; jt < 4; ++jt) *(f32x4*)(st + 16 * jt) = xs[64 * jt]; }
}

__device__ __forceinline__ void sample_chain_item(Frame& F, const Args& a, int seq, int hh) {
    int tidv = FTID(F); asm volatile("" : "+v"(tidv));
    const int lane = tidv & 63, wave = __builtin_amdgcn_readfirstlane(tidv >> 6), fr = lane & 15, fq = lane >> 4;
    const int h = hh * 8 + wave;
    const bf16* Z = (const bf16*)(a.ws + WS_Z); bf16* OAB = (bf16*)(a.ws + WS_OAB);
    const size_t row0 = (size_t)MP + (size_t)seq * DS;
    LAS unsigned char* R = F.lds + wave * CR_BYTES; LAS float* CS = (LAS float*)(F.lds + LC_CS + wave * CS_SAMPLE);
    const f32x4 lgv = *(const f32x4*)(a.in[I_LG] + h * 64 + 4 * fr), lbv = *(const f32x4*)(a.in[I_LB] + h * 64 + 4 * fr);
    wkv_consts_wave(CS, a, h, lane);
    v2u raw[5][6];
    wkv_load_raw(raw, Z, row0, DS, 0, h, true, a.in[I_SSH] + (size_t)seq * RW_COLS, fr, fq);
    v2u vk[4], gk[4]; float bon[4];
    wkv_pre<true>(R, CS, nullptr, nullptr, (const bf16*)(a.ws + WS_W2T) + (size_t)h * 64 * 64, (const bf16*)(a.ws + WS_A2T) + (size_t)h * 64 * 64, raw, DS, vk, gk, bon, fr, fq);
    {
        const float* si = a.in[I_SWKV] + ((size_t)(seq * 16 + h) * 64 + fr) * 64 + 4 * fq; float* so = a.out + O_WKVS + ((size_t)(seq * 16 + h) * 64 + fr) * 64 + 4 * fq;
        f32x4 X[4][4];
#pragma unroll
        for (int cb = 0; cb < 4; ++cb)
#pragma unroll
            for (int jt = 0; jt < 4; ++jt) X[cb][jt] = *(const f32x4*)(si + (size_t)cb * 16 * 64 + 16 * jt);
#pragma unroll
        for (int cb = 0; cb < 4; ++cb) {
            wkv_seq(R, X[cb], cb, fr, fq);
#pragma unroll
            for (int jt = 0; jt < 4; ++jt) *(f32x4*)(so + (size_t)cb * 16 * 64 + 16 * jt) = X[cb][jt];
        }
    }
    wkv_post(R, lgv, lbv, vk, gk, bon, DS, OAB + row0 * (2 * D) + h * 64, fr, fq);
}


template <bool SAMPLE>
__device__ __forceinline__ void attn_item(Frame& F, const Args& a, int seq, int qb, int rep) {
    int tidv = FTID(F); asm volatile("" : "+v"(tidv));
    const int lane = tidv & 63, wave = __builtin_amdgcn_readfirstlane(tidv >> 6), fr = lane & 15, fq = lane >> 4;
    const bf16* Z = (const bf16*)(a.ws + WS_Z); const bf16* KN = (const bf16*)(a.ws + WS_KN);
    bf16* OAB = (bf16*)(a.ws + WS_OAB);
    LAS int* PT = (LAS int*)(F.lds + L_MISC + 64);
    if (SAMPLE) { if (tidv < NPAGES) PT[tidv] = ((const int*)a.in[I_PT])[seq * NPAGES + tidv]; __syncthreads(); }
    LAS float* S = (LAS float*)(F.lds + L_S); LAS unsigned short* SEL = (LAS unsigned short*)(F.lds + L_SEL); LAS int* CNT = (LAS int*)(F.lds + L_CNT);
    const LAS float* BIAS = (const LAS float*)(F.lds + L_BIAS); const LAS unsigned char* LUT = (const LAS unsigned char*)(F.lds + L_LUT);
    constexpr int NQ = SAMPLE ? DS : 16;
    const size_t qrow0 = SAMPLE ? (size_t)MP + (size_t)seq * DS : (size_t)seq * SEQ + (size_t)qb * 16;
    const size_t krow0 = SAMPLE ? (size_t)MP + (size_t)seq * DS : (size_t)seq * SEQ;
    const int ntiles = SAMPLE ? (PAST + DS + 15) / 16 : qb + 1;
    {
        bf16x8 Aq[8][2];
        { const int qr = fr < NQ ? fr : NQ - 1; const bf16* zq = Z + (qrow0 + qr) * NZ + C_QI + fq * 8;
#pragma unroll
          for (int hh = 0; hh < 8; ++hh) { Aq[hh][0] = *(const bf16x8*)(zq + hh * 64); Aq[hh][1] = *(const bf16x8*)(zq + hh * 64 + 32); } }
        float wi[4][8];
#pragma unroll
        for (int r = 0; r < 4; ++r) { const int q = (4 * fq + r) < NQ ? (4 * fq + r) : NQ - 1; const v4u w = *(const v4u*)(Z + (qrow0 + q) * NZ + C_WI);
            const float sc = 0.04419417382f;
            wi[r][0] = bf_lo(w.x) * sc; wi[r][1] = bf_hi(w.x) * sc; wi[r][2] = bf_lo(w.y) * sc; wi[r][3] = bf_hi(w.y) * sc;
            wi[r][4] = bf_lo(w.z) * sc; wi[r][5] = bf_hi(w.z) * sc; wi[r][6] = bf_lo(w.w) * sc; wi[r][7] = bf_hi(w.w) * sc; }
        f32x4 Rp[4][4];
        auto ld_tile = [&](int kt, f32x4 (&R)[4]) {
            const int key = kt * 16 + fr;
            const int knew = (key - PAST) < DS ? (key - PAST) : DS - 1;
            const float* kp = (key >= PAST ? a.out + O_KIS + ((size_t)seq * DS + knew) * 64 : a.in[I_CKI] + ((size_t)PT[(key < PAST ? key : 0) >> 7] * PAGE + (key & (PAGE - 1))) * 64) + fq * 8;
            R[0] = *(const f32x4*)kp; R[1] = *(const f32x4*)(kp + 4); R[2] = *(const f32x4*)(kp + 32); R[3] = *(const f32x4*)(kp + 36);
        };
#pragma unroll
        for (int i = 0; i < 4; ++i) { const int kt = wave + NWAVES * i; if (kt < ntiles) ld_tile(kt, Rp[i]); }
        if (!((PROBE_SA & 1) && rep == 1))
        for (int kt0 = wave; kt0 < ntiles; kt0 += 4 * NWAVES) {
#pragma unroll
            for (int i = 0; i < 4; ++i) { const int kt = kt0 + NWAVES * i;
                if (kt < ntiles) {
                    const bf16x8 Bk0 = pack8(Rp[i][0], Rp[i][1]), Bk1 = pack8(Rp[i][2], Rp[i][3]);
                    if (kt + 4 * NWAVES < ntiles) ld_tile(kt + 4 * NWAVES, Rp[i]);
                    f32x4 sc = {0.f, 0.f, 0.f, 0.f};
#pragma unroll
                    for (int hh = 0; hh < 8; ++hh) { f32x4 c = {0.f, 0.f, 0.f, 0.f};
                        c = __builtin_amdgcn_mfma_f32_16x16x32_bf16(Aq[hh][0], Bk0, c, 0, 0, 0); c = __builtin_amdgcn_mfma_f32_16x16x32_bf16(Aq[hh][1], Bk1, c, 0, 0, 0);
#pragma unroll
                        for (int r = 0; r < 4; ++r) sc[r] += wi[r][hh] * fmaxf(c[r], 0.f); }
#pragma unroll
                    for (int r = 0; r < 4; ++r) S[(4 * fq + r) * SROW + kt * 16 + fr] = sc[r] + 0.0f;
                } }
        }
    }
    __syncthreads();
    {
        const int nqw = SAMPLE ? (wave < DS ? 1 : 0) : 2;
        for (int qq = 0; qq < nqw; ++qq) {
            const int q = SAMPLE ? wave : 2 * wave + qq;
            const int n = SAMPLE ? PAST + q + 1 : qb * 16 + q + 1;
            LAS unsigned short* sel = SEL + q * TOPK;
            if (n <= TOPK || ((PROBE_SA & 2) && rep == 1)) {
#pragma unroll
                for (int i = 0; i < 4; ++i) { const int idx = lane + 64 * i; if (idx < n) sel[idx] = (unsigned short)idx; }
                if (lane == 0) CNT[q] = n < TOPK ? n : TOPK;
            } else {
                unsigned u[33];
#pragma unroll
                for (int i = 0; i < 33; ++i) { const int idx = lane + 64 * i; float x = S[q * SROW + (idx < SROW ? idx : SROW - 1)]; asm volatile("" : "+v"(x));
                    u[i] = idx < n ? sortable(x) : 0u; }
                unsigned Tv = 0u;
                for (int bit = 31; bit >= 0; --bit) {
                    const unsigned cand = Tv | (1u << bit); int c = 0;
#pragma unroll
                    for (int i = 0; i < 33; ++i) c += __popcll(__ballot(u[i] >= cand));
                    if (c >= TOPK) Tv = cand;
                }
                int G = 0;
#pragma unroll
                for (int i = 0; i < 33; ++i) G += __popcll(__ballot(u[i] > Tv));
                const int need = TOPK - G;
                int base = 0, tb = 0;
#pragma unroll
                for (int i = 0; i < 33; ++i) {
                    const bool gt = u[i] > Tv, eq = u[i] == Tv;
                    const unsigned long long meq = __ballot(eq);
                    const int trank = tb + (int)__builtin_amdgcn_mbcnt_hi((unsigned)(meq >> 32), __builtin_amdgcn_mbcnt_lo((unsigned)meq, 0u));
                    const bool take = gt || (eq && trank < need);
                    const unsigned long long mt = __ballot(take);
                    const int pos = base + (int)__builtin_amdgcn_mbcnt_hi((unsigned)(mt >> 32), __builtin_amdgcn_mbcnt_lo((unsigned)mt, 0u));
                    if (take) sel[pos] = (unsigned short)(lane + 64 * i);
                    base += __popcll(mt); tb += __popcll(meq);
                }
                if (lane == 0) CNT[q] = TOPK;
            }
        }
    }
    __syncthreads();
    LAS unsigned char* VST = F.lds + L_S + wave * 8192;
    if (!((PROBE_SA & 4) && rep == 1))
    for (int un = wave; un < NQ * 2; un += NWAVES) {
        const int q = un >> 1, g = un & 1;
        const int cnt = __builtin_amdgcn_readfirstlane(CNT[q]); const int pos = SAMPLE ? PAST + q : qb * 16 + q;
        const size_t qrow = qrow0 + q;
        const int head = g * 8 + (fr & 7);
        const LAS unsigned short* sel = SEL + q * TOPK;
        bf16x8 Bq0, Bq1;
        { const bf16* qp = Z + qrow * NZ + C_Q + head * 64 + fq * 8; const v4u w0 = *(const v4u*)qp, w1 = *(const v4u*)(qp + 32);
          float x[16] = {bf_lo(w0.x), bf_hi(w0.x), bf_lo(w0.y), bf_hi(w0.y), bf_lo(w0.z), bf_hi(w0.z), bf_lo(w0.w), bf_hi(w0.w),
                         bf_lo(w1.x), bf_hi(w1.x), bf_lo(w1.y), bf_hi(w1.y), bf_lo(w1.z), bf_hi(w1.z), bf_lo(w1.w), bf_hi(w1.w)};
          float ss = 0.f;
#pragma unroll
          for (int j = 0; j < 16; ++j) ss += x[j] * x[j];
          ss += __shfl_xor(ss, 16); ss += __shfl_xor(ss, 32);
          const float rs = (0.125f * 1.44269504089f) / sqrtf(ss * (1.f / 64.f) + NORM_EPS);
          const f32x4 g0 = *(const f32x4*)(a.in[I_QG] + fq * 8), g1 = *(const f32x4*)(a.in[I_QG] + fq * 8 + 4), g2 = *(const f32x4*)(a.in[I_QG] + 32 + fq * 8), g3 = *(const f32x4*)(a.in[I_QG] + 36 + fq * 8);
          Bq0 = pack8((f32x4){x[0] * rs * g0[0], x[1] * rs * g0[1], x[2] * rs * g0[2], x[3] * rs * g0[3]}, (f32x4){x[4] * rs * g1[0], x[5] * rs * g1[1], x[6] * rs * g1[2], x[7] * rs * g1[3]});
          Bq1 = pack8((f32x4){x[8] * rs * g2[0], x[9] * rs * g2[1], x[10] * rs * g2[2], x[11] * rs * g2[3]}, (f32x4){x[12] * rs * g3[0], x[13] * rs * g3[1], x[14] * rs * g3[2], x[15] * rs * g3[3]}); }
        f32x4 RB[16];
        float alpha[4]; bf16x8 Pf[4][2];
        float mrun = -INFINITY, sum = 0.f;
#define SA_FENCE asm volatile("" ::: "memory"); __builtin_amdgcn_sched_barrier(0)
#define SA_LDK(j, s) do { const int slot_ = (j) * 16 + fr; const int key_ = sel[slot_ < cnt ? slot_ : cnt - 1]; \
            const float* kp_ = (key_ >= PAST ? a.out + O_KS + ((size_t)seq * DS + (key_ - PAST)) * 128 : a.in[I_CK] + ((size_t)PT[(key_ < PAST ? key_ : 0) >> 7] * PAGE + (key_ & (PAGE - 1))) * 128) + g * 64 + fq * 8; \
            RB[4 * (s)] = *(const f32x4*)kp_; RB[4 * (s) + 1] = *(const f32x4*)(kp_ + 4); RB[4 * (s) + 2] = *(const f32x4*)(kp_ + 32); RB[4 * (s) + 3] = *(const f32x4*)(kp_ + 36); } while (0)
#define SA_LDV(i, p) do { const int r_ = (lane >> 3) + 8 * ((i) & 7); const int slot_ = ((i) >> 3) * 64 + r_; const int key_ = sel[slot_ < cnt ? slot_ : cnt - 1]; \
            const float* vp_ = (key_ >= PAST ? a.out + O_VS + ((size_t)seq * DS + (key_ - PAST)) * 128 : a.in[I_CV] + ((size_t)PT[(key_ < PAST ? key_ : 0) >> 7] * PAGE + (key_ & (PAGE - 1))) * 128) + g * 64 + (lane & 7) * 8; \
            RB[2 * (p)] = *(const f32x4*)vp_; RB[2 * (p) + 1] = *(const f32x4*)(vp_ + 4); } while (0)
#define SA_VPAIR(i) ((i) & 7)
#pragma unroll
        for (int j = 0; j < 4; ++j) SA_LDK(j, j);
        SA_FENCE;
        {
            float lg[4][4];
#pragma unroll
            for (int j = 0; j < 16; ++j) {
                const int t4 = j & 3, ch = j >> 2, sl = j & 3, sb = j * 16;
                const bf16x8 Ak0 = pack8(RB[4 * sl], RB[4 * sl + 1]), Ak1 = pack8(RB[4 * sl + 2], RB[4 * sl + 3]);
                f32x4 c = {0.f, 0.f, 0.f, 0.f};
                c = __builtin_amdgcn_mfma_f32_16x16x32_bf16(Ak0, Bq0, c, 0, 0, 0); c = __builtin_amdgcn_mfma_f32_16x16x32_bf16(Ak1, Bq1, c, 0, 0, 0);
                SA_FENCE;
                if (j + 4 < 16) SA_LDK(j + 4, sl); else { SA_LDV(2 * (j - 12), 2 * sl); SA_LDV(2 * (j - 12) + 1, 2 * sl + 1); }
                SA_FENCE;
                const v2u kw = *(const LAS v2u*)(sel + sb + 4 * fq);
                const int k4[4] = {(int)(kw.x & 0xffffu), (int)(kw.x >> 16), (int)(kw.y & 0xffffu), (int)(kw.y >> 16)};
#pragma unroll
                for (int r = 0; r < 4; ++r) { const bool ok = (sb + 4 * fq + r) < cnt; const int dist = ok ? pos - k4[r] : 0;
                    float bv = BIAS[(int)LUT[dist] * 16 + head]; asm volatile("" : "+v"(bv));
                    lg[t4][r] = ok ? c[r] + bv : -INFINITY; }
                if (t4 == 3) {
                    float mx = mrun;
#pragma unroll
                    for (int u4 = 0; u4 < 4; ++u4)
#pragma unroll
                        for (int r = 0; r < 4; ++r) mx = fmaxf(mx, lg[u4][r]);
                    mx = fmaxf(mx, __shfl_xor(mx, 16)); mx = fmaxf(mx, __shfl_xor(mx, 32));
                    alpha[ch] = __builtin_amdgcn_exp2f(mrun - mx); mrun = mx;
                    float ps = 0.f;
#pragma unroll
                    for (int u4 = 0; u4 < 4; ++u4)
#pragma unroll
                        for (int r = 0; r < 4; ++r) { lg[u4][r] = __builtin_amdgcn_exp2f(lg[u4][r] - mx); ps += lg[u4][r]; }
                    sum = sum * alpha[ch] + ps;
#pragma unroll
                    for (int k2 = 0; k2 < 2; ++k2) Pf[ch][k2] = pack8((f32x4){lg[2 * k2][0], lg[2 * k2][1], lg[2 * k2][2], lg[2 * k2][3]}, (f32x4){lg[2 * k2 + 1][0], lg[2 * k2 + 1][1], lg[2 * k2 + 1][2], lg[2 * k2 + 1][3]});
                }
            }
        }
        f32x4 ao[4];
#pragma unroll
        for (int dt = 0; dt < 4; ++dt) ao[dt] = (f32x4){0.f, 0.f, 0.f, 0.f};
#pragma unroll
        for (int i = 0; i < 32; ++i) {
            const int ch = i >> 3, pr = SA_VPAIR(i);
            { const int r = (lane >> 3) + 8 * (i & 7), c16 = lane & 7;
              *(LAS v4u*)(VST + r * 128 + 16 * (c16 ^ (r & 7))) = __builtin_bit_cast(v4u, pack8(RB[2 * pr], RB[2 * pr + 1])); }
            SA_FENCE;
            if (i + 8 < 32) SA_LDV(i + 8, pr);
            SA_FENCE;
            if ((i & 7) == 7) {
#pragma unroll
                for (int dt = 0; dt < 4; ++dt) ao[dt] = ao[dt] * alpha[ch];
#pragma unroll
                for (int k2 = 0; k2 < 2; ++k2) { const int ra = k2 * 32 + 4 * fq + (fr >> 2), rb = ra + 16;
#pragma unroll
                    for (int dt = 0; dt < 4; ++dt) { const int c16 = 2 * dt + ((fr & 3) >> 1), sub = 8 * (fr & 1);
                        const s16x4 va = __builtin_amdgcn_ds_read_tr16_b64_v4i16((LAS s16x4*)(VST + ra * 128 + 16 * (c16 ^ (ra & 7)) + sub));
                        const s16x4 vb = __builtin_amdgcn_ds_read_tr16_b64_v4i16((LAS s16x4*)(VST + rb * 128 + 16 * (c16 ^ (rb & 7)) + sub));
                        const bf16x8 Av = {va[0], va[1], va[2], va[3], vb[0], vb[1], vb[2], vb[3]};
                        ao[dt] = __builtin_amdgcn_mfma_f32_16x16x32_bf16(Av, Pf[ch][k2], ao[dt], 0, 0, 0); } }
                SA_FENCE;
            }
        }
#undef SA_FENCE
#undef SA_LDK
#undef SA_LDV
#undef SA_VPAIR
        sum += __shfl_xor(sum, 16); sum += __shfl_xor(sum, 32);
        if (fr < 8) {
            const float inv = 1.0f / sum;
#pragma unroll
            for (int dt = 0; dt < 4; ++dt) { const int col = head * 64 + dt * 16 + 4 * fq;
                const v2u gw = *(const v2u*)(Z + qrow * NZ + C_AG + col);
                const float g0 = bf_lo(gw.x), g1 = bf_hi(gw.x), g2 = bf_lo(gw.y), g3 = bf_hi(gw.y);
                v2u o; o.x = pk2(ao[dt][0] * inv * g0 * sigmoidf_(g0), ao[dt][1] * inv * g1 * sigmoidf_(g1)); o.y = pk2(ao[dt][2] * inv * g2 * sigmoidf_(g2), ao[dt][3] * inv * g3 * sigmoidf_(g3));
                if (!(PROBE_SA && rep == 1)) *(v2u*)(OAB + qrow * (2 * D) + D + col) = o; }
        }
    }
}

__device__ __forceinline__ int kv_rowpos(int key, int g) { return key * 2 + (g ^ (((key >> 2) ^ (key >> 3)) & 1)); }
__device__ __forceinline__ int kv_sw(int key) { return 2 * (key & 3) + ((key >> 3) & 1); }

__device__ __forceinline__ void att_dma(LAS unsigned char* stw, const bf16* kt, const bf16* vt, const unsigned (&goff)[2]) {
#pragma unroll
    for (int i = 0; i < 2; ++i) {
        __builtin_amdgcn_global_load_lds((const unsigned*)(kt + goff[i]), (LAS unsigned*)(stw + i * 1024), 16, 0, 0);
        __builtin_amdgcn_global_load_lds((const unsigned*)(vt + goff[i]), (LAS unsigned*)(stw + 16384 + i * 1024), 16, 0, 0); }
}
constexpr int BMP = 65, MT_OFFW = 16 * BMP;
static_assert((MT_OFFW * 4) % 32 == 0 && MT_OFFW * 4 + 4096 <= 8192 + 64, "mask images");
__device__ __forceinline__ void att_mask_tile(const LAS unsigned* BM, int kt, int wave, int lane) {
    const int key = wave * 8 + (lane >> 3), qp = lane & 7;
    const unsigned w0 = BM[(2 * qp) * BMP + kt * 2 + (key >> 5)], w1 = BM[(2 * qp + 1) * BMP + kt * 2 + (key >> 5)];
    const unsigned b0 = (w0 >> (key & 31)) & 1u, b1 = (w1 >> (key & 31)) & 1u;
    ((LAS unsigned*)BM)[MT_OFFW + (kt & 1) * 512 + key * 8 + qp] = (b0 ? 0u : 0xC76Au) | (b1 ? 0u : 0xC76A0000u);
}
template <bool FAR>
__device__ __forceinline__ void att_tile(int kt, int nt64, int qb, int g, int qq, int fr, int fq, int head, float bias_far, float m0h, LAS unsigned char* ST, const LAS unsigned* BM, const LAS float* BIAS, const LAS unsigned char* LUT,
                                         const bf16* kt0, const bf16* vt0, const unsigned (&goff)[2], unsigned ldsw,
                                         const bf16x8 (&Bq)[2][2], const bf16x8 (&Bmk)[2], f32x4 (&ao)[2][4], f32x4 (&lsum)[2]) {
    LAS unsigned char* Kb = ST + (kt & 3) * 32768; LAS unsigned char* Vb = Kb + 16384;
    if (kt + 3 < nt64) att_dma(ST + ((kt + 3) & 3) * 32768 + ldsw, kt0 + (size_t)(kt + 3) * 8192, vt0 + (size_t)(kt + 3) * 8192, goff);
    if (kt + 1 < nt64) att_mask_tile(BM, kt + 1, g * 4 + qq, fq * 16 + fr);
    const LAS unsigned char* MTb = (const LAS unsigned char*)(BM + MT_OFFW) + (kt & 1) * 2048;
    f32x4 cq[2][4];
    {
        bf16x8 Ak[4][2], Am[4];
#pragma unroll
        for (int sub = 0; sub < 4; ++sub) { const int krw = sub * 16 + fr; const int rp = kv_rowpos(krw, g) * 128;
            Ak[sub][0] = *(const LAS bf16x8*)(Kb + rp + 16 * (fq ^ kv_sw(krw))); Ak[sub][1] = *(const LAS bf16x8*)(Kb + rp + 16 * ((4 + fq) ^ kv_sw(krw)));
            Am[sub] = *(const LAS bf16x8*)(MTb + krw * 32 + 16 * (fq & 1)); }
#pragma unroll
        for (int nt = 0; nt < 2; ++nt) {
            const int ql = 4 * qq + 2 * nt + (fr >> 3);
#pragma unroll
            for (int sub = 0; sub < 4; ++sub) {
                f32x4 cin;
#pragma unroll
                for (int r = 0; r < 4; ++r) {
                    float bv = bias_far;
                    if (!FAR) { const int dd = qb * 16 + ql - (kt * 64 + sub * 16 + 4 * fq) - r; bv = BIAS[(int)LUT[dd < 0 ? 0 : dd] * 16 + head]; asm volatile("" : "+v"(bv)); bv -= m0h; }
                    cin[r] = bv;
                }
                cq[nt][sub] = __builtin_amdgcn_mfma_f32_16x16x32_bf16(Am[sub], Bmk[nt], cin, 0, 0, 0);
                cq[nt][sub] = __builtin_amdgcn_mfma_f32_16x16x32_bf16(Ak[sub][0], Bq[nt][0], cq[nt][sub], 0, 0, 0);
            }
        }
#pragma unroll
        for (int sub = 0; sub < 4; ++sub)
#pragma unroll
            for (int nt = 0; nt < 2; ++nt) cq[nt][sub] = __builtin_amdgcn_mfma_f32_16x16x32_bf16(Ak[sub][1], Bq[nt][1], cq[nt][sub], 0, 0, 0);
    }
    bf16x8 Pf[2][2];
#pragma unroll
    for (int nt = 0; nt < 2; ++nt) {
#pragma unroll
        for (int sub = 0; sub < 4; ++sub) {
#pragma unroll
            for (int r = 0; r < 4; ++r) cq[nt][sub][r] = __builtin_amdgcn_exp2f(cq[nt][sub][r]);
            lsum[nt] += cq[nt][sub]; }
#pragma unroll
        for (int k2 = 0; k2 < 2; ++k2) Pf[nt][k2] = pack8(cq[nt][2 * k2], cq[nt][2 * k2 + 1]);
    }
#pragma unroll
    for (int k2 = 0; k2 < 2; ++k2) {
        const int ra = k2 * 32 + 4 * fq + (fr >> 2), rb = ra + 16;
        const int pa = kv_rowpos(ra, g) * 128, pb = kv_rowpos(rb, g) * 128;
#pragma unroll
        for (int dt = 0; dt < 4; ++dt) { const int c16 = 2 * dt + ((fr & 3) >> 1), sub8 = 8 * (fr & 1);
            const s16x4 va = __builtin_amdgcn_ds_read_tr16_b64_v4i16((LAS s16x4*)(Vb + pa + 16 * (c16 ^ kv_sw(ra)) + sub8));
            const s16x4 vb = __builtin_amdgcn_ds_read_tr16_b64_v4i16((LAS s16x4*)(Vb + pb + 16 * (c16 ^ kv_sw(rb)) + sub8));
            const bf16x8 Av = {va[0], va[1], va[2], va[3], vb[0], vb[1], vb[2], vb[3]};
            ao[0][dt] = __builtin_amdgcn_mfma_f32_16x16x32_bf16(Av, Pf[0][k2], ao[0][dt], 0, 0, 0);
            ao[1][dt] = __builtin_amdgcn_mfma_f32_16x16x32_bf16(Av, Pf[1][k2], ao[1][dt], 0, 0, 0); }
    }
    if (kt + 3 < nt64) asm volatile("s_waitcnt vmcnt(8)" ::: "memory"); else if (kt + 2 < nt64) asm volatile("s_waitcnt vmcnt(4)" ::: "memory"); else asm volatile("s_waitcnt vmcnt(0)" ::: "memory");
    LDS_WAIT(); __builtin_amdgcn_s_barrier(); asm volatile("" ::: "memory");
}

constexpr int Q_P2P_ = MP / 256, Q_PCH_ = NB * 16, Q_P2S_ = 8, Q_PA1_ = 56, Q_SAT_ = DB, Q_SCH_ = DB * 2, Q_PAT_ = NB * (SEQ / 16), Q_SG_ = 2 * (NZ / 256);
constexpr int QB_PCH_ = Q_P2P_, QB_P2S_ = QB_PCH_ + Q_PCH_, QB_PA1_ = QB_P2S_ + Q_P2S_, QB_SAT_ = QB_PA1_ + Q_PA1_, QB_SCH_ = QB_SAT_ + Q_SAT_, QB_PA2_ = QB_SCH_ + Q_SCH_, Q_TOTAL_ = QB_PA2_ + Q_PAT_ - Q_PA1_;
__device__ __forceinline__ int q_pa_index(int it) { return (it >= QB_PA1_ && it < QB_SAT_) ? it - QB_PA1_ : ((it >= QB_PA2_ && it < Q_TOTAL_) ? it - QB_PA2_ + Q_PA1_ : -1); }
constexpr int CW_P1A = 1024, CW_P1B = 1088, CW_P2P = 1152, CW_P2S = 1216, CW_P1X = 1280  ;
constexpr int QI_PITCH = 1040;
__device__ __forceinline__ void attn_prompt_item(Frame& F, const Args& a, int b, int qb, int rep, int staged, unsigned* qctr) {
    int tidv = FTID(F); asm volatile("" : "+v"(tidv));
    const int tid = tidv, lane = tidv & 63, wave = __builtin_amdgcn_readfirstlane(tidv >> 6), fr = lane & 15, fq = lane >> 4;
    const bf16* Z = (const bf16*)(a.ws + WS_Z); const bf16* KN = (const bf16*)(a.ws + WS_KN);
    bf16* OAB = (bf16*)(a.ws + WS_OAB);
    LAS float* S = (LAS float*)(F.lds + L_S); LAS unsigned* BM = (LAS unsigned*)(F.lds + L_SEL);
    const LAS float* BIAS = (const LAS float*)(F.lds + L_BIAS); const LAS unsigned char* LUT = (const LAS unsigned char*)(F.lds + L_LUT);
    const size_t qrow0 = (size_t)b * SEQ + (size_t)qb * 16, krow0 = (size_t)b * SEQ;
    const int ntiles = qb + 1;
    const int g = wave >> 2, qq = wave & 3, head = g * 8 + (fr & 7);
    const int nt64 = (qb * 16 + 16 + 63) >> 6;
    LAS unsigned char* ST = F.lds + L_S;
    unsigned goff[2];
#pragma unroll
    for (int i = 0; i < 2; ++i) { const int o = 2048 * wave + 1024 * i + 16 * lane, row = o >> 7, key = row >> 1, gg = (row & 1) ^ (((key >> 2) ^ (key >> 3)) & 1), c8 = ((o >> 4) & 7) ^ kv_sw(key);
        goff[i] = (unsigned)(key * 128 + gg * 64 + c8 * 8); }
    const unsigned ldsw = 2048u * (unsigned)wave;
    const bf16* kt0 = KN + krow0 * 128; const bf16* vt0 = (const bf16*)(a.ws + WS_VN) + krow0 * 128;
    v4u qraw[2][2]; v2u gwv[2][4];
    const f32x4 g0 = *(const f32x4*)(a.in[I_QG] + fq * 8), g1 = *(const f32x4*)(a.in[I_QG] + fq * 8 + 4), g2 = *(const f32x4*)(a.in[I_QG] + 32 + fq * 8), g3 = *(const f32x4*)(a.in[I_QG] + 36 + fq * 8);
#pragma unroll
    for (int nt = 0; nt < 2; ++nt) { const bf16* zrow = Z + (qrow0 + 4 * qq + 2 * nt + (fr >> 3)) * NZ;
        qraw[nt][0] = *(const v4u*)(zrow + C_Q + head * 64 + fq * 8); qraw[nt][1] = *(const v4u*)(zrow + C_Q + head * 64 + fq * 8 + 32);
#pragma unroll
        for (int dt = 0; dt < 4; ++dt) gwv[nt][dt] = *(const v2u*)(zrow + C_AG + head * 64 + dt * 16 + 4 * fq); }
    {
        bf16x8 Aq[8][2];
        if (staged) { const LAS unsigned char* zq = F.lds + L_HIST + fr * QI_PITCH + fq * 16;
#pragma unroll
          for (int hh = 0; hh < 8; ++hh) { Aq[hh][0] = *(const LAS bf16x8*)(zq + hh * 128); Aq[hh][1] = *(const LAS bf16x8*)(zq + hh * 128 + 64); } }
        else { const bf16* zq = Z + (qrow0 + fr) * NZ + C_QI + fq * 8;
#pragma unroll
          for (int hh = 0; hh < 8; ++hh) { Aq[hh][0] = *(const bf16x8*)(zq + hh * 64); Aq[hh][1] = *(const bf16x8*)(zq + hh * 64 + 32); } }
        float wi[4][8];
#pragma unroll
        for (int r = 0; r < 4; ++r) { const v4u w = *(const v4u*)(Z + (qrow0 + 4 * fq + r) * NZ + C_WI);
            const float sc = 0.04419417382f;
            wi[r][0] = bf_lo(w.x) * sc; wi[r][1] = bf_hi(w.x) * sc; wi[r][2] = bf_lo(w.y) * sc; wi[r][3] = bf_hi(w.y) * sc;
            wi[r][4] = bf_lo(w.z) * sc; wi[r][5] = bf_hi(w.z) * sc; wi[r][6] = bf_lo(w.w) * sc; wi[r][7] = bf_hi(w.w) * sc; }
        const bf16* kbase = (const bf16*)(a.ws + WS_KIN) + krow0 * 64 + (size_t)fr * 64 + fq * 8;
        bf16x8 Bp[4][2];
#pragma unroll
        for (int i = 0; i < 4; ++i) { const int kt = wave + NWAVES * i; if (kt < ntiles) { Bp[i][0] = *(const bf16x8*)(kbase + (size_t)kt * 1024); Bp[i][1] = *(const bf16x8*)(kbase + (size_t)kt * 1024 + 32); } }
        if (!((PROBE_AT & 1) && rep == 1))
        for (int kt0 = wave; kt0 < ntiles; kt0 += 4 * NWAVES) {
#pragma unroll
            for (int i = 0; i < 4; ++i) { const int kt = kt0 + NWAVES * i;
                if (kt < ntiles) {
                    const bf16x8 Bk0 = Bp[i][0], Bk1 = Bp[i][1];
                    const int kn = kt + 4 * NWAVES; if (kn < ntiles) { Bp[i][0] = *(const bf16x8*)(kbase + (size_t)kn * 1024); Bp[i][1] = *(const bf16x8*)(kbase + (size_t)kn * 1024 + 32); }
                    f32x4 sc = {0.f, 0.f, 0.f, 0.f};
#pragma unroll
                    for (int hh = 0; hh < 8; ++hh) { f32x4 c = {0.f, 0.f, 0.f, 0.f};
                        c = __builtin_amdgcn_mfma_f32_16x16x32_bf16(Aq[hh][0], Bk0, c, 0, 0, 0); c = __builtin_amdgcn_mfma_f32_16x16x32_bf16(Aq[hh][1], Bk1, c, 0, 0, 0);
#pragma unroll
                        for (int r = 0; r < 4; ++r) sc[r] += wi[r][hh] * fmaxf(c[r], 0.f); }
#pragma unroll
                    for (int r = 0; r < 4; ++r) S[(4 * fq + r) * SROW + kt * 16 + fr] = sc[r] + 0.0f;
                } }
        }
    }
    __syncthreads();
    unsigned nxt_draw = 0u;
    {
        if (tid == 0) nxt_draw = __hip_atomic_fetch_add(qctr, 1u, RLX_AGENT);
        LAS unsigned* hist = (LAS unsigned*)(F.lds + L_HIST + wave * 2048);
        const int q0 = 2 * wave, n0 = qb * 16 + q0 + 1, n1 = n0 + 1;
        LAS unsigned* bm0 = BM + q0 * BMP; LAS unsigned* bm1 = bm0 + BMP;
        const bool all = n1 <= TOPK;
        unsigned u0[32], u1[32];
        const int nb = (n1 + 511) >> 9;
#pragma unroll
        for (int i = 0; i < 32; ++i) { u0[i] = 0u; u1[i] = 0u; }
        if (!all) {
#pragma unroll
            for (int i = 0; i < 32; ++i) if ((i >> 3) < nb) { const int idx = lane + 64 * i;
                float x0 = S[q0 * SROW + idx], x1 = S[(q0 + 1) * SROW + idx]; asm volatile("" : "+v"(x0), "+v"(x1));
                u0[i] = idx < n0 ? sortable(x0) : 0u; u1[i] = idx < n1 ? sortable(x1) : 0u; }
        }
        LDS_WAIT(); __builtin_amdgcn_s_barrier(); asm volatile("" ::: "memory");
#pragma unroll
        for (int t = 0; t < 3; ++t) if (t < nt64) att_dma(ST + t * 32768 + ldsw, kt0 + (size_t)t * 8192, vt0 + (size_t)t * 8192, goff);
        if ((PROBE_AT & 2) && rep == 1) {} else
        if (all) {
#pragma unroll
            for (int i = 0; i < 4; ++i) { const unsigned long long m0 = __ballot(lane + 64 * i < n0), m1 = __ballot(lane + 64 * i < n1);
                if (lane == 0) { bm0[2 * i] = (unsigned)m0; bm0[2 * i + 1] = (unsigned)(m0 >> 32); bm1[2 * i] = (unsigned)m1; bm1[2 * i + 1] = (unsigned)(m1 >> 32); } }
            if (lane < 56) { bm0[8 + lane] = 0u; bm1[8 + lane] = 0u; }
        } else {
            unsigned pf0 = 0u, pf1 = 0u; int need0 = TOPK, need1 = TOPK, cb0 = 0, cb1 = 0;
            {
                unsigned d0 = 0u, d1 = 0u;
#pragma unroll 1
                for (int bit = 7; bit >= 0; --bit) {
                    const unsigned c0 = (d0 | (1u << bit)) << 24, c1 = (d1 | (1u << bit)) << 24; int k0 = 0, k1 = 0;
#pragma unroll
                    for (int i = 0; i < 32; ++i) if ((i >> 3) < nb) { k0 += __popcll(__ballot(u0[i] >= c0)); k1 += __popcll(__ballot(u1[i] >= c1)); }
                    if (k0 >= TOPK) d0 |= 1u << bit; if (k1 >= TOPK) d1 |= 1u << bit;
                }
                int a0 = 0, a1 = 0; const unsigned e0 = (d0 + 1u) << 24, e1 = (d1 + 1u) << 24;
#pragma unroll
                for (int i = 0; i < 32; ++i) if ((i >> 3) < nb) { a0 += __popcll(__ballot(u0[i] >= e0)); a1 += __popcll(__ballot(u1[i] >= e1)); }
                need0 -= a0; need1 -= a1; pf0 = d0; pf1 = d1;
            }
#pragma unroll 1
            for (int p = 1; p < 4; ++p) {
                const int sh = 24 - 8 * p;
                *(LAS v4u*)(hist + 4 * lane) = (v4u){0u, 0u, 0u, 0u}; *(LAS v4u*)(hist + 256 + 4 * lane) = (v4u){0u, 0u, 0u, 0u};
#pragma unroll
                for (int i = 0; i < 32; ++i) if ((i >> 3) < nb) {
                    const bool m0 = (u0[i] >> (sh + 8)) == pf0, m1 = (u1[i] >> (sh + 8)) == pf1;
                    if (m0) (void)__hip_atomic_fetch_add(hist + ((u0[i] >> sh) & 255u), 1u, __ATOMIC_RELAXED, __HIP_MEMORY_SCOPE_WORKGROUP);
                    if (m1) (void)__hip_atomic_fetch_add(hist + 256 + ((u1[i] >> sh) & 255u), 1u, __ATOMIC_RELAXED, __HIP_MEMORY_SCOPE_WORKGROUP); }
                const v4u c0 = *(const LAS v4u*)(hist + 4 * lane), c1 = *(const LAS v4u*)(hist + 256 + 4 * lane);
                const int ls0 = (int)(c0.x + c0.y + c0.z + c0.w), ls1 = (int)(c1.x + c1.y + c1.z + c1.w);
                int pr0 = ls0, pr1 = ls1;
#define SCAN_STEP(ctrl, rmask) { pr0 += __builtin_amdgcn_update_dpp(0, pr0, ctrl, rmask, 0xF, false); pr1 += __builtin_amdgcn_update_dpp(0, pr1, ctrl, rmask, 0xF, false); }
                SCAN_STEP(0x111, 0xF) SCAN_STEP(0x112, 0xF) SCAN_STEP(0x114, 0xF) SCAN_STEP(0x118, 0xF) SCAN_STEP(0x142, 0xA) SCAN_STEP(0x143, 0xC)
#undef SCAN_STEP
                const int tot0 = __builtin_amdgcn_readlane(pr0, 63), tot1 = __builtin_amdgcn_readlane(pr1, 63);
                const int exc0 = tot0 - pr0, exc1 = tot1 - pr1, inc0 = exc0 + ls0, inc1 = exc1 + ls1;
                const int hl0 = __builtin_ctzll(__ballot(exc0 < need0 && inc0 >= need0)), hl1 = __builtin_ctzll(__ballot(exc1 < need1 && inc1 >= need1));
                int d0, ab0, d1, ab1;
                { int cum = exc0; if (cum + (int)c0.w >= need0) { d0 = 3; ab0 = cum; } else { cum += (int)c0.w; if (cum + (int)c0.z >= need0) { d0 = 2; ab0 = cum; } else { cum += (int)c0.z; if (cum + (int)c0.y >= need0) { d0 = 1; ab0 = cum; } else { cum += (int)c0.y; d0 = 0; ab0 = cum; } } } }
                { int cum = exc1; if (cum + (int)c1.w >= need1) { d1 = 3; ab1 = cum; } else { cum += (int)c1.w; if (cum + (int)c1.z >= need1) { d1 = 2; ab1 = cum; } else { cum += (int)c1.z; if (cum + (int)c1.y >= need1) { d1 = 1; ab1 = cum; } else { cum += (int)c1.y; d1 = 0; ab1 = cum; } } } }
                { const int k0 = d0 == 3 ? (int)c0.w : d0 == 2 ? (int)c0.z : d0 == 1 ? (int)c0.y : (int)c0.x, k1 = d1 == 3 ? (int)c1.w : d1 == 2 ? (int)c1.z : d1 == 1 ? (int)c1.y : (int)c1.x;
                  cb0 = __builtin_amdgcn_readlane(k0, hl0); cb1 = __builtin_amdgcn_readlane(k1, hl1); }
                d0 = __builtin_amdgcn_readlane(d0 + 4 * lane, hl0); ab0 = __builtin_amdgcn_readlane(ab0, hl0); d1 = __builtin_amdgcn_readlane(d1 + 4 * lane, hl1); ab1 = __builtin_amdgcn_readlane(ab1, hl1);
                need0 -= ab0; pf0 = (pf0 << 8) | (unsigned)d0; need1 -= ab1; pf1 = (pf1 << 8) | (unsigned)d1;
                if (p < 3 && need0 == cb0 && need1 == cb1) { pf0 <<= sh; pf1 <<= sh; break; }
            }
            unsigned w0 = 0u, w1 = 0u;
            if (need0 == cb0 && need1 == cb1) {
#pragma unroll
                for (int i = 0; i < 32; ++i) if ((i >> 3) < nb) { const unsigned long long mt0 = __ballot(u0[i] >= pf0), mt1 = __ballot(u1[i] >= pf1);
                    w0 = lane == 2 * i ? (unsigned)mt0 : (lane == 2 * i + 1 ? (unsigned)(mt0 >> 32) : w0); w1 = lane == 2 * i ? (unsigned)mt1 : (lane == 2 * i + 1 ? (unsigned)(mt1 >> 32) : w1); }
            } else {
                int tb0 = 0, tb1 = 0;
#pragma unroll
                for (int i = 0; i < 32; ++i) if ((i >> 3) < nb) {
                    const bool e0 = u0[i] == pf0, e1 = u1[i] == pf1;
                    const unsigned long long me0 = __ballot(e0), me1 = __ballot(e1);
                    const int r0 = tb0 + (int)__builtin_amdgcn_mbcnt_hi((unsigned)(me0 >> 32), __builtin_amdgcn_mbcnt_lo((unsigned)me0, 0u)), r1 = tb1 + (int)__builtin_amdgcn_mbcnt_hi((unsigned)(me1 >> 32), __builtin_amdgcn_mbcnt_lo((unsigned)me1, 0u));
                    const unsigned long long mt0 = __ballot(u0[i] > pf0 || (e0 && r0 < need0)), mt1 = __ballot(u1[i] > pf1 || (e1 && r1 < need1));
                    w0 = lane == 2 * i ? (unsigned)mt0 : (lane == 2 * i + 1 ? (unsigned)(mt0 >> 32) : w0); w1 = lane == 2 * i ? (unsigned)mt1 : (lane == 2 * i + 1 ? (unsigned)(mt1 >> 32) : w1);
                    tb0 += __popcll(me0); tb1 += __popcll(me1);
                }
            }
            bm0[lane] = w0; bm1[lane] = w1;
        }
    }
    __syncthreads();
    {
        bf16x8 Bq[2][2];
        {
#pragma unroll
          for (int nt = 0; nt < 2; ++nt) { const v4u w0 = qraw[nt][0], w1 = qraw[nt][1];
            float x[16] = {bf_lo(w0.x), bf_hi(w0.x), bf_lo(w0.y), bf_hi(w0.y), bf_lo(w0.z), bf_hi(w0.z), bf_lo(w0.w), bf_hi(w0.w),
                           bf_lo(w1.x), bf_hi(w1.x), bf_lo(w1.y), bf_hi(w1.y), bf_lo(w1.z), bf_hi(w1.z), bf_lo(w1.w), bf_hi(w1.w)};
            float ss = 0.f;
#pragma unroll
            for (int j = 0; j < 16; ++j) ss += x[j] * x[j];
            ss += __shfl_xor(ss, 16); ss += __shfl_xor(ss, 32);
            const float rs = (0.125f * 1.44269504089f) / sqrtf(ss * (1.f / 64.f) + NORM_EPS);
            Bq[nt][0] = pack8((f32x4){x[0] * rs * g0[0], x[1] * rs * g0[1], x[2] * rs * g0[2], x[3] * rs * g0[3]}, (f32x4){x[4] * rs * g1[0], x[5] * rs * g1[1], x[6] * rs * g1[2], x[7] * rs * g1[3]});
            Bq[nt][1] = pack8((f32x4){x[8] * rs * g2[0], x[9] * rs * g2[1], x[10] * rs * g2[2], x[11] * rs * g2[3]}, (f32x4){x[12] * rs * g3[0], x[13] * rs * g3[1], x[14] * rs * g3[2], x[15] * rs * g3[3]}); } }
        bf16x8 Bmk[2];
#pragma unroll
        for (int nt = 0; nt < 2; ++nt) { const int jq = 4 * qq + 2 * nt + (fr >> 3) - 8 * fq; v4u w;
            w.x = (jq == 0 ? 0x3F80u : 0u) | (jq == 1 ? 0x3F800000u : 0u); w.y = (jq == 2 ? 0x3F80u : 0u) | (jq == 3 ? 0x3F800000u : 0u);
            w.z = (jq == 4 ? 0x3F80u : 0u) | (jq == 5 ? 0x3F800000u : 0u); w.w = (jq == 6 ? 0x3F80u : 0u) | (jq == 7 ? 0x3F800000u : 0u);
            Bmk[nt] = __builtin_bit_cast(bf16x8, w); }
        att_mask_tile(BM, 0, wave, lane);
        const float m0h = ((const LAS float*)(F.lds + L_M0))[head];
        const float bias_far = BIAS[31 * 16 + head] - m0h;
        f32x4 ao[2][4];
#pragma unroll
        for (int nt = 0; nt < 2; ++nt)
#pragma unroll
            for (int dt = 0; dt < 4; ++dt) ao[nt][dt] = (f32x4){0.f, 0.f, 0.f, 0.f};
        f32x4 lsum[2] = {(f32x4){0.f, 0.f, 0.f, 0.f}, (f32x4){0.f, 0.f, 0.f, 0.f}};
        if (tid == 0) F.MISC[1] = nxt_draw;
        if (nt64 > 2) asm volatile("s_waitcnt vmcnt(8)" ::: "memory"); else if (nt64 > 1) asm volatile("s_waitcnt vmcnt(4)" ::: "memory"); else asm volatile("s_waitcnt vmcnt(0)" ::: "memory");
        LDS_WAIT(); __builtin_amdgcn_s_barrier(); asm volatile("" ::: "memory");
        {
            const int nx = q_pa_index((int)F.MISC[1]);
            if (nx >= 0) { const size_t nrow = (size_t)(nx & 7) * SEQ + (size_t)((SEQ / 16 - 1) - (nx >> 3)) * 16 + 2 * wave;
#pragma unroll
                for (int i = 0; i < 2; ++i) __builtin_amdgcn_global_load_lds((const unsigned*)(Z + (nrow + i) * NZ + C_QI + lane * 8), (LAS unsigned*)(F.lds + L_HIST + (2 * wave + i) * QI_PITCH), 16, 0, 0); }
        }
        int nfar = (qb * 16 - 113 - 63 + 64) >> 6; nfar = nfar < 0 ? 0 : (nfar > nt64 ? nt64 : nfar);
        if (!((PROBE_AT & 4) && rep == 1)) {
#pragma unroll 1
        for (int kt = 0; kt < nfar; ++kt) att_tile<true>(kt, nt64, qb, g, qq, fr, fq, head, bias_far, m0h, ST, BM, BIAS, LUT, kt0, vt0, goff, ldsw, Bq, Bmk, ao, lsum);
#pragma unroll 1
        for (int kt = nfar; kt < nt64; ++kt) att_tile<false>(kt, nt64, qb, g, qq, fr, fq, head, bias_far, m0h, ST, BM, BIAS, LUT, kt0, vt0, goff, ldsw, Bq, Bmk, ao, lsum);
        } else { asm volatile("s_waitcnt vmcnt(0)" ::: "memory"); __syncthreads(); }
#pragma unroll
        for (int nt = 0; nt < 2; ++nt) {
            float l = (lsum[nt][0] + lsum[nt][1]) + (lsum[nt][2] + lsum[nt][3]); l += __shfl_xor(l, 16); l += __shfl_xor(l, 32);
            const float inv = 1.0f / l;
            const size_t qrow = qrow0 + 4 * qq + 2 * nt + (fr >> 3);
#pragma unroll
            for (int dt = 0; dt < 4; ++dt) { const int col = head * 64 + dt * 16 + 4 * fq;
                const v2u gw = gwv[nt][dt];
                const float g0 = bf_lo(gw.x), g1 = bf_hi(gw.x), g2 = bf_lo(gw.y), g3 = bf_hi(gw.y);
                v2u o; o.x = pk2(ao[nt][dt][0] * inv * g0 * sigmoidf_(g0), ao[nt][dt][1] * inv * g1 * sigmoidf_(g1)); o.y = pk2(ao[nt][dt][2] * inv * g2 * sigmoidf_(g2), ao[nt][dt][3] * inv * g3 * sigmoidf_(g3));
                if (!(PROBE_AT && rep == 1)) *(v2u*)(OAB + qrow * (2 * D) + D + col) = o; }
        }
    }
}

template <bool FENCE>
__device__ __forceinline__ void dep_signal(Frame& F, unsigned* ctr) {
    asm volatile("s_waitcnt vmcnt(0)" ::: "memory");
    __syncthreads();
    if (FTID(F) == 0) { if (FENCE) { __builtin_amdgcn_fence(__ATOMIC_RELEASE, "agent"); asm volatile("s_waitcnt vmcnt(0)" ::: "memory"); } (void)xb_add(ctr, 1u); }
}
__device__ __forceinline__ void dep_arrive_xcd(Frame& F, unsigned* xcnt, unsigned* ctr, unsigned x) {
    asm volatile("s_waitcnt vmcnt(0)" ::: "memory");
    __syncthreads();
    if (FTID(F) == 0) { const unsigned nloc = F.MISC[8];
        if (nloc == 0u) { __builtin_amdgcn_fence(__ATOMIC_RELEASE, "agent"); asm volatile("s_waitcnt vmcnt(0)" ::: "memory"); (void)xb_add(ctr, 1u); }
        else if (xb_add(&xcnt[16 * x], 1u) + 1u == nloc) { __builtin_amdgcn_fence(__ATOMIC_RELEASE, "agent"); asm volatile("s_waitcnt vmcnt(0)" ::: "memory"); (void)xb_add(ctr, nloc); } }
}
template <bool ACQ>
__device__ __forceinline__ void dep_wait(Frame& F, unsigned* ctr, unsigned target) {
    if (FTID(F) == 0) { unsigned sp = 0u; while (xb_ld(ctr) < target) { __builtin_amdgcn_s_sleep(2); if (++sp > (1u << 24)) break; }
        if (ACQ) __builtin_amdgcn_fence(__ATOMIC_ACQUIRE, "agent"); }
    __syncthreads();
    asm volatile("" ::: "memory");
}
__device__ __forceinline__ void p3_queue(Frame& F, const Args& a, int rep) {
    { const int tid0 = FTID(F);
    { LAS float* BIAS = (LAS float*)(F.lds + L_BIAS); LAS unsigned char* LUT = (LAS unsigned char*)(F.lds + L_LUT);
      for (int i = tid0; i < 512; i += NWAVES * 64) BIAS[i] = a.in[I_RB][i] * 1.44269504089f;
      for (int d = tid0; d < 2112; d += NWAVES * 64) {
          int b = d;
          if (d >= 16) b = d < 19 ? 16 : d < 21 ? 17 : d < 24 ? 18 : d < 27 ? 19 : d < 31 ? 20 : d < 35 ? 21 : d < 40 ? 22 : d < 46 ? 23 : d < 52 ? 24 : d < 59 ? 25 : d < 67 ? 26 : d < 77 ? 27 : d < 87 ? 28 : d < 99 ? 29 : d < 113 ? 30 : 31;
          LUT[d] = (unsigned char)b; } }
    __syncthreads();
    if (tid0 < 16) {
        float gq = 0.f, gk = 0.f, mb = -INFINITY;
        for (int i = 0; i < 64; ++i) { gq = fmaxf(gq, fabsf(a.in[I_QG][i])); gk = fmaxf(gk, fabsf(a.in[I_KG][i])); }
        for (int b = 0; b < 32; ++b) mb = fmaxf(mb, ((const LAS float*)(F.lds + L_BIAS))[b * 16 + tid0]);
        ((LAS float*)(F.lds + L_M0))[tid0] = 8.f * 1.44269504089f * 1.02f * gq * gk + mb;
    }
    }
    unsigned* qctr = (unsigned*)(F.ctl + CW_QUEUE + 64 * rep);
    unsigned* p1b = (unsigned*)(F.ctl + CW_P1B); unsigned* p2p = (unsigned*)(F.ctl + CW_P2P); unsigned* p2s = (unsigned*)(F.ctl + CW_P2S);
    int okp = 0, oks = 0;
    int pf = -1, staged = 0;
    for (;;) {
        __syncthreads();
        int it;
        if (pf >= 0) it = pf;
        else { if (FTID(F) == 0) F.MISC[0] = __hip_atomic_fetch_add(qctr, 1u, RLX_AGENT);
            __syncthreads();
            it = (int)F.MISC[0]; }
        const int st = staged; pf = -1; staged = 0;
        if (it >= Q_TOTAL_) break;
        const int sub = rep == 0 ? 15 : PROBE_SUB;
        if (it < QB_PCH_) {
            if (rep == 0) { p2_rows(a, it * 256, it * 256 + 256, (it & 7) == 7 ? (it >> 3) : 0, (it & 7) == 7 ? (it >> 3) + 1 : 0, F.wave, NWAVES, FLANE()); dep_signal<false>(F, p2p); } }
        else if (it < QB_P2S_) { if (sub & 1) chain_item(F, a, (it - QB_PCH_) >> 4, (it - QB_PCH_) & 15, rep); }
        else if (it < QB_PA1_) {
            if (rep == 0) { const int j = it - QB_P2S_;
                dep_wait<false>(F, p1b, Q_SG_);
                p2_rows(a, MP + 64 * j, MP + 64 * j + 64, NB + 16 * j, NB + 16 * j + 16, F.wave, NWAVES, FLANE());
                dep_signal<false>(F, p2s); } }
        else if (it >= QB_SAT_ && it < QB_SCH_) { if (sub & 2) { if (!oks) { dep_wait<false>(F, p2s, Q_P2S_); oks = 1; } attn_item<true>(F, a, it - QB_SAT_, 0, rep); } }
        else if (it >= QB_SCH_ && it < QB_PA2_) { const int k = it - QB_SCH_; if (sub & 8) { if (!oks) { dep_wait<false>(F, p2s, Q_P2S_); oks = 1; } sample_chain_item(F, a, k >> 1, k & 1); } }
        else { const int k = q_pa_index(it);
            if (sub & 4) { if (!okp) { dep_wait<false>(F, p2p, Q_P2P_); okp = 1; }
                attn_prompt_item(F, a, k & 7, (SEQ / 16 - 1) - (k >> 3), rep, st, qctr);
                pf = (int)F.MISC[1]; staged = q_pa_index(pf) >= 0 ? 1 : 0; } }
    }
}

template <bool MERGE>
__device__ __forceinline__ void sample_rows_piece(Frame& F, const Args& a, int p) {
    const int lane = FLANE(), wave = F.wave, fr = lane & 15, fq = lane >> 4, tid = wave * 64 + lane;
    const int rt = p >> 4, ct = p & 15, r0 = MP + rt * 32, c0 = ct * 64;
    constexpr int LDA = MERGE ? 2 * D : D, KW = MERGE ? 256 : 128, NKS = KW / 32;
    const bf16* A = (const bf16*)(a.ws + (MERGE ? WS_OAB : WS_MG)) + (size_t)(r0 + fr) * LDA + wave * KW + fq * 8;
    const bf16* B = (const bf16*)(a.ws + (MERGE ? WS_WPAB : WS_WOUT)) + (size_t)(c0 + fr) * LDA + wave * KW + fq * 8;
    bf16x8 Af[2][NKS], Bf[4][NKS];
#pragma unroll
    for (int ks = 0; ks < NKS; ++ks) {
#pragma unroll
        for (int m = 0; m < 2; ++m) Af[m][ks] = *(const bf16x8*)(A + (size_t)m * 16 * LDA + ks * 32);
#pragma unroll
        for (int n = 0; n < 4; ++n) Bf[n][ks] = *(const bf16x8*)(B + (size_t)n * 16 * LDA + ks * 32); }
    f32x4 acc[2][4];
#pragma unroll
    for (int m = 0; m < 2; ++m)
#pragma unroll
        for (int n = 0; n < 4; ++n) acc[m][n] = (f32x4){0.f, 0.f, 0.f, 0.f};
#pragma unroll
    for (int ks = 0; ks < NKS; ++ks)
#pragma unroll
        for (int m = 0; m < 2; ++m)
#pragma unroll
            for (int n = 0; n < 4; ++n) acc[m][n] = __builtin_amdgcn_mfma_f32_16x16x32_bf16(Af[m][ks], Bf[n][ks], acc[m][n], 0, 0, 0);
    LAS float* P = (LAS float*)(F.lds + RING_OFF);
#pragma unroll
    for (int m = 0; m < 2; ++m)
#pragma unroll
        for (int n = 0; n < 4; ++n)
#pragma unroll
            for (int r = 0; r < 4; ++r) P[wave * 2048 + (m * 16 + 4 * fq + r) * 64 + n * 16 + fr] = acc[m][n][r];
    __syncthreads();
    const int row = tid >> 4, c4 = (tid & 15) * 4;
    f32x4 s0 = {0.f, 0.f, 0.f, 0.f}, s1 = {0.f, 0.f, 0.f, 0.f};
#pragma unroll
    for (int w = 0; w < 4; ++w) { s0 += *(const LAS f32x4*)(P + w * 2048 + row * 64 + c4); s1 += *(const LAS f32x4*)(P + (4 + w) * 2048 + row * 64 + c4); }
    if (MERGE) {
        const bf16* zr = (const bf16*)(a.ws + WS_Z) + (size_t)(r0 + row) * NZ + c0 + c4;
        const f32x4 ga = up4(*(const v2u*)(zr + C_GA)), gb = up4(*(const v2u*)(zr + C_GB));
        *(v2u*)((bf16*)(a.ws + WS_MG) + (size_t)(r0 + row) * D + c0 + c4) = dn4(s0 * ga + s1 * gb);
    } else {
        const f32x4 xv = *(const f32x4*)(a.in[I_XS] + (size_t)(r0 - MP + row) * D + c0 + c4);
        *(f32x4*)(a.out + O_Y + (size_t)(r0 + row) * D + c0 + c4) = xv + s0 + s1;
    }
    __syncthreads();
}

__global__ void __launch_bounds__(NWAVES * 64, 2) hybrid_fwd(Args args) {
    extern __shared__ __attribute__((aligned(16))) unsigned char lds[];
    Frame F;
    F.lds = (LAS unsigned char*)lds;
    F.MISC = (volatile LAS unsigned*)(F.lds + L_MISC);
    F.wave = __builtin_amdgcn_readfirstlane((int)threadIdx.x >> 6);
    F.G = gridDim.x; { const int bx = blockIdx.x; F.vcu = (F.G % 8 == 0) ? (bx % 8) * (F.G / 8) + bx / 8 : bx; }
    unsigned char* ws = args.ws;
    F.ctl = (gu32*)(ws + WS_CTL);
    { const int t0 = FTID(F); if (t0 < 32) F.MISC[t0] = 0u; }
    __syncthreads();
    XcdBarrier bar; bar.bar = (unsigned*)(F.ctl + CW_BAR) + args.li * XCD_BAR_WORDS; bar.x = 0; bar.st = nullptr; bar.wave = F.wave;
    if (MK_N_LAUNCHES == 1) bar = xcd_barrier_post((unsigned*)(F.ctl + CW_BAR) + args.li * XCD_BAR_WORDS, F.MISC + 8, F.wave);
    const int lo = args.ph_lo, hi = args.ph_hi;
#define IN(k) (lo <= (k) && (k) < hi)
#define BOTH(k) (IN(k) && IN((k) + 1))
#define GRID_BAR() xcd_barrier<true, false>(bar)

    for (int rep = 0; rep < REPS(0); ++rep)
    if (IN(0)) { p0_prologue(F, args); if (BOTH(0)) GRID_BAR(); }
    for (int rep = 0; rep < REPS(1); ++rep)
    if (IN(1)) {
        pg8::Gemm g{(const bf16*)(ws + WS_XN), (const bf16*)(ws + WS_WIN), M, NZ, D, D, D, nullptr, nullptr}; pg8::StaticOrder S; S.init(MP, NZ, F.G, (int)blockIdx.x);
        EpiZ E{(bf16*)(ws + WS_Z)};
        pg8::gemm_phase<EpiZ, pg8::StaticOrder>(F.lds + RING_OFF, g, S, E, F.wave);
        dep_arrive_xcd(F, (unsigned*)(F.ctl + CW_P1X), (unsigned*)(F.ctl + CW_P1A), bar.x);
        for (int j = (int)blockIdx.x; j < Q_SG_; j += F.G) {
            pg8::OneUnit S1{MP / 256 + j / (NZ / 256), j % (NZ / 256)}; EpiZT<true> E1{(bf16*)(ws + WS_Z)};
            pg8::gemm_phase<EpiZT<true>, pg8::OneUnit>(F.lds + RING_OFF, g, S1, E1, F.wave);
            dep_signal<false>(F, (unsigned*)(F.ctl + CW_P1B));
        }
    }
    for (int rep = 0; rep < REPS(3); ++rep)
    if (IN(3)) { if (rep == 0) dep_wait<false>(F, (unsigned*)(F.ctl + CW_P1A), (unsigned)F.G); p3_queue(F, args, rep); if (BOTH(3)) GRID_BAR(); }
    for (int rep = 0; rep < REPS(4); ++rep)
    if (IN(4)) {
        pg8::Gemm g{(const bf16*)(ws + WS_OAB), (const bf16*)(ws + WS_WPAB), MP, D, D, 2 * D, 2 * D, (const bf16*)(ws + WS_OAB) + D, (const bf16*)(ws + WS_WPAB) + D}; pg8::TwoHalfOrder S; S.init(MP, D, F.G, (int)blockIdx.x);
        EpiMerge E{(const bf16*)(ws + WS_Z), (bf16*)(ws + WS_MG)};
        pg8::gemm_phase<EpiMerge, pg8::TwoHalfOrder>(F.lds + RING_OFF, g, S, E, F.wave);
        for (int p = blockIdx.x; p < 256; p += F.G) sample_rows_piece<true>(F, args, p);
        if ((IN(4) && IN(6)) || rep + 1 < REPS(4)) GRID_BAR();
    }
    for (int rep = 0; rep < REPS(6); ++rep)
    if (IN(6)) {
        pg8::Gemm g{(const bf16*)(ws + WS_MG), (const bf16*)(ws + WS_WOUT), MP, D, D, D, D, nullptr, nullptr}; pg8::StaticOrder S; S.init(MP, D, F.G, (int)blockIdx.x);
        EpiOut E{args.in[I_XP], args.in[I_XS], args.out + O_Y};
        pg8::gemm_phase<EpiOut, pg8::StaticOrder>(F.lds + RING_OFF, g, S, E, F.wave);
        for (int p = blockIdx.x; p < 256; p += F.G) sample_rows_piece<false>(F, args, p);
        if (rep + 1 < REPS(6)) GRID_BAR();
    }
#undef IN
#undef BOTH
}

extern "C" void kernel_launch(void* const* d_in, const int* in_sizes, int n_in, void* d_out, int out_size, void* d_ws, size_t ws_size, hipStream_t stream) {
    static int grid = 0;
    if (grid == 0) {
        if (n_in != 26 || in_sizes[0] != MP * D || (size_t)out_size != O_END || ws_size < WS_END) {
            fprintf(stderr, "kernel_launch: unexpected shapes: n_in %d in0 %d out %d ws %zu (need %zu)\n", n_in, n_in > 0 ? in_sizes[0] : -1, out_size, ws_size, (size_t)WS_END); grid = -1; return; }
        int dev = 0, cus = 0, per_cu = 0;
        if (hipGetDevice(&dev) != hipSuccess || hipDeviceGetAttribute(&cus, hipDeviceAttributeMultiprocessorCount, dev) != hipSuccess) { grid = -1; return; }
        if (hipFuncSetAttribute((const void*)hybrid_fwd, hipFuncAttributeMaxDynamicSharedMemorySize, LDS_BYTES) != hipSuccess) { fprintf(stderr, "kernel_launch: hipFuncSetAttribute failed\n"); grid = -1; return; }
        if (hipOccupancyMaxActiveBlocksPerMultiprocessor(&per_cu, (const void*)hybrid_fwd, NWAVES * 64, LDS_BYTES) != hipSuccess || per_cu < 1) { fprintf(stderr, "kernel_launch: occupancy query says %d blocks per CU\n", per_cu); (void)hipGetLastError(); grid = -1; return; }
        grid = cus;
    }
    if (grid < 0) return;
    (void)hipMemsetAsync((char*)d_ws + WS_CTL, 0, CTL_ZERO_BYTES, stream);
    Args a{};
    for (int i = 0; i < 26; ++i) a.in[i] = (const float*)d_in[i];
    a.out = (float*)d_out; a.ws = (unsigned char*)d_ws;
    constexpr int NPH = 7;
#if MK_N_LAUNCHES == 1
#if defined(PROBE_PRELAUNCH_LO)
    a.ph_lo = PROBE_PRELAUNCH_LO; a.ph_hi = PROBE_PRELAUNCH_HI; a.li = 1;
    hipLaunchKernelGGL(hybrid_fwd, dim3(grid), dim3(NWAVES * 64), LDS_BYTES, stream, a);
#endif
    a.ph_lo = 0; a.ph_hi = NPH; a.li = 0;
    hipLaunchKernelGGL(hybrid_fwd, dim3(grid), dim3(NWAVES * 64), LDS_BYTES, stream, a);
#else
    for (int li = 0; li < NPH; ++li) { a.ph_lo = li; a.ph_hi = li + 1; a.li = 0; hipLaunchKernelGGL(hybrid_fwd, dim3(grid), dim3(NWAVES * 64), LDS_BYTES, stream, a); }
#endif
}
```

Before: 943.9 us.

## Replace grid barrier before output GEMM with per-row-block counters and retune kernels

Removes the grid-wide barrier between the merge GEMM and the output GEMM. Per-M-block completion counters plus write-through stores let output GEMM tiles start as soon as their input rows are merged. Merge-mode sample rows now run from a dynamic queue at the end of the attention phase, gated by their own counters. The change also restructures the sample indexer MFMA to cut redundant work, batches LDS and global loads in the epilogues and top-k, stages indexer weights into LDS, and changes the tile-grouping constant WGM. The counter spin-waits risk stalls or ordering bugs if the fences are insufficient.

```diff
diff --git a/kernel.hip b/kernel.hip
--- a/kernel.hip
+++ b/kernel.hip
@@ -24,7 +24,7 @@
 typedef short bf16x8 __attribute__((ext_vector_type(8)));
 typedef float f32x4 __attribute__((ext_vector_type(4)));
 typedef unsigned u32x4 __attribute__((ext_vector_type(4)));
-constexpr int BM = 256, BK = 64, HALF = 128, HTB = HALF * BK * 2  , STAGE_BYTES = 8 * HTB, NXCD = 8, WGM = 8;
+constexpr int BM = 256, BK = 64, HALF = 128, HTB = HALF * BK * 2  , STAGE_BYTES = 8 * HTB, NXCD = 8, WGM = 4;
 
 __host__ __device__ __forceinline__ int lds_byte(int r, int c) { const int st = (r >> 4) * 2 + (c >> 5), rr = r & 15, cc = c & 31, ob = rr * 64 + cc * 2; return st * 1024 + (ob ^ (((ob >> 9) & 1) << 5)); }
 __host__ __device__ __forceinline__ void stage_rc(int b, int& R, int& C) { const int st = b / 1024, sb = b % 1024, swz = sb ^ (((sb >> 9) & 1) << 5); R = (st >> 1) * 16 + swz / 64; C = (st & 1) * 32 + (swz % 64) / 2; }
@@ -36,7 +36,7 @@
 struct StaticOrder {
     int nM, nN, nwg, G, c;
     __host__ __device__ void init(int M, int N, int G_, int c_) { nM = M / BM; nN = N / BM; nwg = nM * nN; G = G_; c = c_; }
-    __host__ __device__ bool next(int i, Unit& u) const {
+    __host__ __device__ __forceinline__ bool next(int i, Unit& u) const {
         const long L = (long)i * G + c; if (L >= nwg) return false;
         int wgid = (int)L; { const int q = nwg / NXCD, r = nwg % NXCD, xcd = wgid % NXCD, off = wgid / NXCD; wgid = (xcd < r ? xcd * (q + 1) : r * (q + 1) + (xcd - r) * q) + off; }
         const int nig = WGM * nN, gid = wgid / nig, fm = gid * WGM, gsz = (nM - fm) < WGM ? (nM - fm) : WGM;
@@ -52,9 +52,16 @@
     __device__ __forceinline__ void done(const Unit&) const {}
 };
 struct TwoHalfOrder : StaticOrder {
-    __host__ __device__ bool next(int i, Unit& u) const { if (!StaticOrder::next(i >> 1, u)) return false; u.half = i & 1; return true; }
+    __host__ __device__ __forceinline__ bool next(int i, Unit& u) const { if (!StaticOrder::next(i >> 1, u)) return false; u.half = i & 1; return true; }
 };
 
+struct WaitStatic : StaticOrder {
+    unsigned* ctr; int wave; unsigned target;
+    __device__ __forceinline__ void a_ready(const Unit& u) const {
+        if (lane_now() == 0) { unsigned sp = 0u; while (__hip_atomic_load(ctr + 16 * u.pm, __ATOMIC_RELAXED, __HIP_MEMORY_SCOPE_AGENT) < target) { __builtin_amdgcn_s_sleep(1); if (++sp > (1u << 24)) break; } }
+        asm volatile("" ::: "memory");
+    }
+};
 __device__ __forceinline__ unsigned cvt_pk_bf16(float lo, float hi) { unsigned r; asm volatile("v_cvt_pk_bf16_f32 %0, %1, %2" : "=v"(r) : "v"(lo), "v"(hi)); return r; }
 
 template <class Epi, class Sched>
@@ -407,28 +414,41 @@
         const int row0 = u.pm * 256 + wr * 64 + fr, col0 = u.pn * 256 + wc * 32 + 8 * fq;
         if (u.half == 0) {
 #pragma unroll
-            for (int ai = 0; ai < 2; ++ai)
-#pragma unroll
-                for (int m = 0; m < 4; ++m) { const bf16* zr = Zb + (size_t)(row0 + ai * 128 + m * 16) * NZ + col0;
-#pragma unroll
-                    for (int bj = 0; bj < 2; ++bj) { const v4u ga = *(const v4u*)(zr + C_GA + bj * 128), gb = *(const v4u*)(zr + C_GB + bj * 128);
+            for (int ai = 0; ai < 2; ++ai) {
+                v4u gav[4][2], gbv[4][2];
+#pragma unroll
+                for (int m = 0; m < 4; ++m)
+#pragma unroll
+                    for (int bj = 0; bj < 2; ++bj) { const bf16* zr = Zb + (size_t)(row0 + ai * 128 + m * 16) * NZ + col0; gav[m][bj] = *(const v4u*)(zr + C_GA + bj * 128); gbv[m][bj] = *(const v4u*)(zr + C_GB + bj * 128); }
+                asm volatile("" : "+v"(gav[0][0]), "+v"(gav[1][0]), "+v"(gav[2][0]), "+v"(gav[3][0]), "+v"(gbv[0][1]), "+v"(gbv[1][1]), "+v"(gbv[2][1]), "+v"(gbv[3][1]));
+#pragma unroll
+                for (int m = 0; m < 4; ++m) {
+#pragma unroll
+                    for (int bj = 0; bj < 2; ++bj) { const v4u ga = gav[m][bj], gb = gbv[m][bj];
 #define RT_(a_, b_) ((a_) * __builtin_amdgcn_rcpf(b_))
                         f32x4& v0 = acc[ai][bj][m][0]; f32x4& v1 = acc[ai][bj][m][1];
                         v0[0] *= RT_(bf_lo(ga.x), bf_lo(gb.x)); v0[1] *= RT_(bf_hi(ga.x), bf_hi(gb.x)); v0[2] *= RT_(bf_lo(ga.y), bf_lo(gb.y)); v0[3] *= RT_(bf_hi(ga.y), bf_hi(gb.y));
                         v1[0] *= RT_(bf_lo(ga.z), bf_lo(gb.z)); v1[1] *= RT_(bf_hi(ga.z), bf_hi(gb.z)); v1[2] *= RT_(bf_lo(ga.w), bf_lo(gb.w)); v1[3] *= RT_(bf_hi(ga.w), bf_hi(gb.w));
 #undef RT_
-                    } }
+                    } } }
         } else {
+            v4u gzv[2][4][2];
 #pragma unroll
             for (int ai = 0; ai < 2; ++ai)
 #pragma unroll
+                for (int m = 0; m < 4; ++m)
+#pragma unroll
+                    for (int bj = 0; bj < 2; ++bj) gzv[ai][m][bj] = *(const v4u*)(Zb + (size_t)(row0 + ai * 128 + m * 16) * NZ + C_GB + col0 + bj * 128);
+#pragma unroll
+            for (int ai = 0; ai < 2; ++ai)
+#pragma unroll
                 for (int m = 0; m < 4; ++m) { const size_t row = (size_t)(row0 + ai * 128 + m * 16);
 #pragma unroll
-                    for (int bj = 0; bj < 2; ++bj) { const v4u gz = *(const v4u*)(Zb + row * NZ + C_GB + col0 + bj * 128);
+                    for (int bj = 0; bj < 2; ++bj) { const v4u gz = gzv[ai][m][bj];
                         const f32x4 v0 = acc[ai][bj][m][0], v1 = acc[ai][bj][m][1];
                         v4u w; w.x = pg8::cvt_pk_bf16(v0[0] * bf_lo(gz.x), v0[1] * bf_hi(gz.x)); w.y = pg8::cvt_pk_bf16(v0[2] * bf_lo(gz.y), v0[3] * bf_hi(gz.y));
                         w.z = pg8::cvt_pk_bf16(v1[0] * bf_lo(gz.z), v1[1] * bf_hi(gz.z)); w.w = pg8::cvt_pk_bf16(v1[2] * bf_lo(gz.w), v1[3] * bf_hi(gz.w));
-                        *(v4u*)(O + row * D + col0 + bj * 128) = w; } }
+                        ST_AGENT128(O + row * D + col0 + bj * 128, w); } }
         }
     }
 };
@@ -438,14 +458,37 @@
     __device__ __forceinline__ void operator()(const f32x4 (&acc)[2][2][4][2], const pg8::Unit& u, int wr, int wc, int fr, int fq) const {
         const int row0 = u.pm * 256 + wr * 64 + fr, col0 = u.pn * 256 + wc * 32 + 4 * fq;
         const float* xb = u.pm < MP / 256 ? xp : xs - (size_t)MP * D;
-#pragma unroll
-        for (int ai = 0; ai < 2; ++ai)
-#pragma unroll
-            for (int m = 0; m < 4; ++m) { const size_t off = (size_t)(row0 + ai * 128 + m * 16) * D + col0;
-#pragma unroll
-                for (int bj = 0; bj < 2; ++bj)
-#pragma unroll
-                    for (int n = 0; n < 2; ++n) { const f32x4 xv = *(const f32x4*)(xb + off + bj * 128 + n * 16); *(f32x4*)(Y + off + bj * 128 + n * 16) = xv + acc[ai][bj][m][n]; } }
+        f32x4 xa[4][2][2], xc[4][2][2];
+#pragma unroll
+        for (int m = 0; m < 4; ++m)
+#pragma unroll
+            for (int bj = 0; bj < 2; ++bj)
+#pragma unroll
+                for (int n = 0; n < 2; ++n) xa[m][bj][n] = *(const f32x4*)(xb + (size_t)(row0 + m * 16) * D + col0 + bj * 128 + n * 16);
+#pragma unroll
+        for (int m = 0; m < 4; ++m)
+#pragma unroll
+            for (int bj = 0; bj < 2; ++bj)
+#pragma unroll
+                for (int n = 0; n < 2; ++n) xa[m][bj][n] += acc[0][bj][m][n];
+#pragma unroll
+        for (int m = 0; m < 4; ++m)
+#pragma unroll
+            for (int bj = 0; bj < 2; ++bj)
+#pragma unroll
+                for (int n = 0; n < 2; ++n) xc[m][bj][n] = *(const f32x4*)(xb + (size_t)(row0 + 128 + m * 16) * D + col0 + bj * 128 + n * 16);
+#pragma unroll
+        for (int m = 0; m < 4; ++m)
+#pragma unroll
+            for (int bj = 0; bj < 2; ++bj)
+#pragma unroll
+                for (int n = 0; n < 2; ++n) *(f32x4*)(Y + (size_t)(row0 + m * 16) * D + col0 + bj * 128 + n * 16) = xa[m][bj][n];
+#pragma unroll
+        for (int m = 0; m < 4; ++m)
+#pragma unroll
+            for (int bj = 0; bj < 2; ++bj)
+#pragma unroll
+                for (int n = 0; n < 2; ++n) *(f32x4*)(Y + (size_t)(row0 + 128 + m * 16) * D + col0 + bj * 128 + n * 16) = xc[m][bj][n] + acc[1][bj][m][n];
     }
 };
 
@@ -561,8 +604,8 @@
 #pragma unroll
         for (int nt = 0; nt < 4; ++nt) {
             bf16x8 Bw0, Bw1, Ba0, Ba1;
-            if (GLOBALW) { const bf16* w2 = W2g + (size_t)(4 * fr + nt) * 64 + fq * 8; const bf16* a2 = A2g + (size_t)(4 * fr + nt) * 64 + fq * 8;
-                Bw0 = *(const bf16x8*)w2; Bw1 = *(const bf16x8*)(w2 + 32); Ba0 = *(const bf16x8*)a2; Ba1 = *(const bf16x8*)(a2 + 32); }
+            if (GLOBALW) { const GAS bf16* w2 = (const GAS bf16*)W2g + (size_t)(4 * fr + nt) * 64 + fq * 8; const GAS bf16* a2 = (const GAS bf16*)A2g + (size_t)(4 * fr + nt) * 64 + fq * 8;
+                Bw0 = *(const GAS bf16x8*)w2; Bw1 = *(const GAS bf16x8*)(w2 + 32); Ba0 = *(const GAS bf16x8*)a2; Ba1 = *(const GAS bf16x8*)(a2 + 32); }
             else { const LAS unsigned char* w2 = W2l + (4 * fr + nt) * 128; const LAS unsigned char* a2 = A2l + (4 * fr + nt) * 128;
                 Bw0 = *(const LAS bf16x8*)(w2 + 16 * (fq ^ (fr & 7))); Bw1 = *(const LAS bf16x8*)(w2 + 16 * ((4 + fq) ^ (fr & 7)));
                 Ba0 = *(const LAS bf16x8*)(a2 + 16 * (fq ^ (fr & 7))); Ba1 = *(const LAS bf16x8*)(a2 + 16 * ((4 + fq) ^ (fr & 7))); }
@@ -681,6 +724,7 @@
 }
 __device__ __forceinline__ void wkv_seq(LAS unsigned char* R, f32x4 (&X)[4], int cb, int fr, int fq) { SeqOps o; wkv_seq_load(R, o, cb, fr, fq); asm volatile("" ::: "memory"); wkv_seq_step(R, o, X, cb, fr, fq); }
 
+template <bool WT = false>
 __device__ __forceinline__ void wkv_post(const LAS unsigned char* R, const f32x4 lg, const f32x4 lb, const v2u (&vkp)[4], const v2u (&gkp)[4], const float (&bon)[4], int tvalid, bf16* oab_row0, int fr, int fq) {
     f32x4 o[4];
 #pragma unroll
@@ -692,7 +736,7 @@
         const f32x4 gv = up4(gkp[r]);
         f32x4 y = d * __builtin_amdgcn_rsqf(var + LNX_EPS) * lg + lb + up4(vkp[r]) * bon[r];
         y = y * gv * sig4(gv);
-        if (4 * fq + r < tvalid) *(v2u*)(oab_row0 + (size_t)(4 * fq + r) * (2 * D) + 4 * fr) = dn4(y);
+        if (4 * fq + r < tvalid) { if (WT) ST_AGENT64(oab_row0 + (size_t)(4 * fq + r) * (2 * D) + 4 * fr, dn4(y)); else *(v2u*)(oab_row0 + (size_t)(4 * fq + r) * (2 * D) + 4 * fr) = dn4(y); }
     }
 }
 
@@ -794,7 +838,7 @@
             for (int jt = 0; jt < 4; ++jt) *(f32x4*)(so + (size_t)cb * 16 * 64 + 16 * jt) = X[cb][jt];
         }
     }
-    wkv_post(R, lgv, lbv, vk, gk, bon, DS, OAB + row0 * (2 * D) + h * 64, fr, fq);
+    wkv_post<true>(R, lgv, lbv, vk, gk, bon, DS, OAB + row0 * (2 * D) + h * 64, fr, fq);
 }
 
 
@@ -812,18 +856,16 @@
     const size_t qrow0 = SAMPLE ? (size_t)MP + (size_t)seq * DS : (size_t)seq * SEQ + (size_t)qb * 16;
     const size_t krow0 = SAMPLE ? (size_t)MP + (size_t)seq * DS : (size_t)seq * SEQ;
     const int ntiles = SAMPLE ? (PAST + DS + 15) / 16 : qb + 1;
+    static_assert(SAMPLE && NQ == 4, "attn_item: the sample form only");
     {
-        bf16x8 Aq[8][2];
-        { const int qr = fr < NQ ? fr : NQ - 1; const bf16* zq = Z + (qrow0 + qr) * NZ + C_QI + fq * 8;
-#pragma unroll
-          for (int hh = 0; hh < 8; ++hh) { Aq[hh][0] = *(const bf16x8*)(zq + hh * 64); Aq[hh][1] = *(const bf16x8*)(zq + hh * 64 + 32); } }
-        float wi[4][8];
-#pragma unroll
-        for (int r = 0; r < 4; ++r) { const int q = (4 * fq + r) < NQ ? (4 * fq + r) : NQ - 1; const v4u w = *(const v4u*)(Z + (qrow0 + q) * NZ + C_WI);
-            const float sc = 0.04419417382f;
-            wi[r][0] = bf_lo(w.x) * sc; wi[r][1] = bf_hi(w.x) * sc; wi[r][2] = bf_lo(w.y) * sc; wi[r][3] = bf_hi(w.y) * sc;
-            wi[r][4] = bf_lo(w.z) * sc; wi[r][5] = bf_hi(w.z) * sc; wi[r][6] = bf_lo(w.w) * sc; wi[r][7] = bf_hi(w.w) * sc; }
-        f32x4 Rp[4][4];
+        bf16x8 Bqi[2][2];
+        float w01[2];
+        { const bf16* zq = Z + (qrow0 + (fr >> 2)) * NZ;
+#pragma unroll
+          for (int c = 0; c < 2; ++c) { const int hh = 4 * c + (fr & 3);
+              Bqi[c][0] = *(const bf16x8*)(zq + C_QI + hh * 64 + fq * 8); Bqi[c][1] = *(const bf16x8*)(zq + C_QI + hh * 64 + fq * 8 + 32);
+              w01[c] = bf1(zq[C_WI + hh]) * 0.04419417382f; } }
+        constexpr int NF = 6; f32x4 Rp[NF][4];
         auto ld_tile = [&](int kt, f32x4 (&R)[4]) {
             const int key = kt * 16 + fr;
             const int knew = (key - PAST) < DS ? (key - PAST) : DS - 1;
@@ -831,22 +873,23 @@
             R[0] = *(const f32x4*)kp; R[1] = *(const f32x4*)(kp + 4); R[2] = *(const f32x4*)(kp + 32); R[3] = *(const f32x4*)(kp + 36);
         };
 #pragma unroll
-        for (int i = 0; i < 4; ++i) { const int kt = wave + NWAVES * i; if (kt < ntiles) ld_tile(kt, Rp[i]); }
+        for (int i = 0; i < NF; ++i) { const int kt = wave + NWAVES * i; if (kt < ntiles) ld_tile(kt, Rp[i]); }
         if (!((PROBE_SA & 1) && rep == 1))
-        for (int kt0 = wave; kt0 < ntiles; kt0 += 4 * NWAVES) {
-#pragma unroll
-            for (int i = 0; i < 4; ++i) { const int kt = kt0 + NWAVES * i;
+        for (int kt0 = wave; kt0 < ntiles; kt0 += NF * NWAVES) {
+#pragma unroll
+            for (int i = 0; i < NF; ++i) { const int kt = kt0 + NWAVES * i;
                 if (kt < ntiles) {
-                    const bf16x8 Bk0 = pack8(Rp[i][0], Rp[i][1]), Bk1 = pack8(Rp[i][2], Rp[i][3]);
-                    if (kt + 4 * NWAVES < ntiles) ld_tile(kt + 4 * NWAVES, Rp[i]);
-                    f32x4 sc = {0.f, 0.f, 0.f, 0.f};
-#pragma unroll
-                    for (int hh = 0; hh < 8; ++hh) { f32x4 c = {0.f, 0.f, 0.f, 0.f};
-                        c = __builtin_amdgcn_mfma_f32_16x16x32_bf16(Aq[hh][0], Bk0, c, 0, 0, 0); c = __builtin_amdgcn_mfma_f32_16x16x32_bf16(Aq[hh][1], Bk1, c, 0, 0, 0);
-#pragma unroll
-                        for (int r = 0; r < 4; ++r) sc[r] += wi[r][hh] * fmaxf(c[r], 0.f); }
-#pragma unroll
-                    for (int r = 0; r < 4; ++r) S[(4 * fq + r) * SROW + kt * 16 + fr] = sc[r] + 0.0f;
+                    const bf16x8 Ak0 = pack8(Rp[i][0], Rp[i][1]), Ak1 = pack8(Rp[i][2], Rp[i][3]);
+                    if (kt + NF * NWAVES < ntiles) ld_tile(kt + NF * NWAVES, Rp[i]);
+                    f32x4 c0 = {0.f, 0.f, 0.f, 0.f}, c1 = {0.f, 0.f, 0.f, 0.f};
+                    c0 = __builtin_amdgcn_mfma_f32_16x16x32_bf16(Ak0, Bqi[0][0], c0, 0, 0, 0); c0 = __builtin_amdgcn_mfma_f32_16x16x32_bf16(Ak1, Bqi[0][1], c0, 0, 0, 0);
+                    c1 = __builtin_amdgcn_mfma_f32_16x16x32_bf16(Ak0, Bqi[1][0], c1, 0, 0, 0); c1 = __builtin_amdgcn_mfma_f32_16x16x32_bf16(Ak1, Bqi[1][1], c1, 0, 0, 0);
+                    f32x4 sc;
+#pragma unroll
+                    for (int r = 0; r < 4; ++r) { float t = w01[0] * fmaxf(c0[r], 0.f) + w01[1] * fmaxf(c1[r], 0.f);
+                        DPP_ADD(t, 0xB1); DPP_ADD(t, 0x4E);
+                        sc[r] = t + 0.0f; }
+                    if ((fr & 3) == 0) *(LAS f32x4*)(S + (fr >> 2) * SROW + kt * 16 + 4 * fq) = sc;
                 } }
         }
     }
@@ -864,8 +907,14 @@
             } else {
                 unsigned u[33];
 #pragma unroll
-                for (int i = 0; i < 33; ++i) { const int idx = lane + 64 * i; float x = S[q * SROW + (idx < SROW ? idx : SROW - 1)]; asm volatile("" : "+v"(x));
-                    u[i] = idx < n ? sortable(x) : 0u; }
+                for (int b3 = 0; b3 < 3; ++b3) {
+                    float xs[11];
+#pragma unroll
+                    for (int j = 0; j < 11; ++j) { const int idx = lane + 64 * (11 * b3 + j); xs[j] = S[q * SROW + (idx < SROW ? idx : SROW - 1)]; }
+                    asm volatile("" : "+v"(xs[0]), "+v"(xs[1]), "+v"(xs[2]), "+v"(xs[3]), "+v"(xs[4]), "+v"(xs[5]), "+v"(xs[6]), "+v"(xs[7]), "+v"(xs[8]), "+v"(xs[9]), "+v"(xs[10]));
+#pragma unroll
+                    for (int j = 0; j < 11; ++j) { const int i = 11 * b3 + j, idx = lane + 64 * i; u[i] = idx < n ? sortable(xs[j]) : 0u; }
+                }
                 unsigned Tv = 0u;
                 for (int bit = 31; bit >= 0; --bit) {
                     const unsigned cand = Tv | (1u << bit); int c = 0;
@@ -941,10 +990,14 @@
                 SA_FENCE;
                 const v2u kw = *(const LAS v2u*)(sel + sb + 4 * fq);
                 const int k4[4] = {(int)(kw.x & 0xffffu), (int)(kw.x >> 16), (int)(kw.y & 0xffffu), (int)(kw.y >> 16)};
-#pragma unroll
-                for (int r = 0; r < 4; ++r) { const bool ok = (sb + 4 * fq + r) < cnt; const int dist = ok ? pos - k4[r] : 0;
-                    float bv = BIAS[(int)LUT[dist] * 16 + head]; asm volatile("" : "+v"(bv));
-                    lg[t4][r] = ok ? c[r] + bv : -INFINITY; }
+                int li4[4]; float bv4[4];
+#pragma unroll
+                for (int r = 0; r < 4; ++r) { const bool ok = (sb + 4 * fq + r) < cnt; li4[r] = (int)LUT[ok ? pos - k4[r] : 0]; }
+#pragma unroll
+                for (int r = 0; r < 4; ++r) bv4[r] = BIAS[li4[r] * 16 + head];
+                asm volatile("" : "+v"(bv4[0]), "+v"(bv4[1]), "+v"(bv4[2]), "+v"(bv4[3]));
+#pragma unroll
+                for (int r = 0; r < 4; ++r) { const bool ok = (sb + 4 * fq + r) < cnt; lg[t4][r] = ok ? c[r] + bv4[r] : -INFINITY; }
                 if (t4 == 3) {
                     float mx = mrun;
 #pragma unroll
@@ -1001,7 +1054,7 @@
                 const v2u gw = *(const v2u*)(Z + qrow * NZ + C_AG + col);
                 const float g0 = bf_lo(gw.x), g1 = bf_hi(gw.x), g2 = bf_lo(gw.y), g3 = bf_hi(gw.y);
                 v2u o; o.x = pk2(ao[dt][0] * inv * g0 * sigmoidf_(g0), ao[dt][1] * inv * g1 * sigmoidf_(g1)); o.y = pk2(ao[dt][2] * inv * g2 * sigmoidf_(g2), ao[dt][3] * inv * g3 * sigmoidf_(g3));
-                if (!(PROBE_SA && rep == 1)) *(v2u*)(OAB + qrow * (2 * D) + D + col) = o; }
+                if (!(PROBE_SA && rep == 1)) ST_AGENT64(OAB + qrow * (2 * D) + D + col, o); }
         }
     }
 }
@@ -1009,11 +1062,21 @@
 __device__ __forceinline__ int kv_rowpos(int key, int g) { return key * 2 + (g ^ (((key >> 2) ^ (key >> 3)) & 1)); }
 __device__ __forceinline__ int kv_sw(int key) { return 2 * (key & 3) + ((key >> 3) & 1); }
 
+__device__ __forceinline__ void glds16_asm(const void* gsrc, unsigned lds_dst) {
+    unsigned keep;
+    asm volatile("s_mov_b32 %0, m0\n\ts_mov_b32 m0, %2\n\ts_nop 0\n\tglobal_load_lds_dwordx4 %1, off\n\ts_mov_b32 m0, %0" : "=&s"(keep) : "v"(gsrc), "s"(lds_dst) : "memory");
+}
 __device__ __forceinline__ void att_dma(LAS unsigned char* stw, const bf16* kt, const bf16* vt, const unsigned (&goff)[2]) {
-#pragma unroll
-    for (int i = 0; i < 2; ++i) {
-        __builtin_amdgcn_global_load_lds((const unsigned*)(kt + goff[i]), (LAS unsigned*)(stw + i * 1024), 16, 0, 0);
-        __builtin_amdgcn_global_load_lds((const unsigned*)(vt + goff[i]), (LAS unsigned*)(stw + 16384 + i * 1024), 16, 0, 0); }
+    const unsigned d = (unsigned)__builtin_amdgcn_readfirstlane((int)(unsigned)(size_t)stw);
+    const bf16* k0 = kt + goff[0]; const bf16* v0 = vt + goff[0]; const bf16* k1 = kt + goff[1]; const bf16* v1 = vt + goff[1];
+    unsigned keep;
+    asm volatile("s_mov_b32 %0, m0\n\t"
+                 "s_mov_b32 m0, %5\n\ts_nop 0\n\tglobal_load_lds_dwordx4 %1, off\n\t"
+                 "s_add_u32 m0, %5, 0x4000\n\ts_nop 0\n\tglobal_load_lds_dwordx4 %2, off\n\t"
+                 "s_add_u32 m0, %5, 0x400\n\ts_nop 0\n\tglobal_load_lds_dwordx4 %3, off\n\t"
+                 "s_add_u32 m0, %5, 0x4400\n\ts_nop 0\n\tglobal_load_lds_dwordx4 %4, off\n\t"
+                 "s_mov_b32 m0, %0"
+                 : "=&s"(keep) : "v"(k0), "v"(v0), "v"(k1), "v"(v1), "s"(d) : "memory", "scc");
 }
 constexpr int BMP = 65, MT_OFFW = 16 * BMP;
 static_assert((MT_OFFW * 4) % 32 == 0 && MT_OFFW * 4 + 4096 <= 8192 + 64, "mask images");
@@ -1028,8 +1091,6 @@
                                          const bf16* kt0, const bf16* vt0, const unsigned (&goff)[2], unsigned ldsw,
                                          const bf16x8 (&Bq)[2][2], const bf16x8 (&Bmk)[2], f32x4 (&ao)[2][4], f32x4 (&lsum)[2]) {
     LAS unsigned char* Kb = ST + (kt & 3) * 32768; LAS unsigned char* Vb = Kb + 16384;
-    if (kt + 3 < nt64) att_dma(ST + ((kt + 3) & 3) * 32768 + ldsw, kt0 + (size_t)(kt + 3) * 8192, vt0 + (size_t)(kt + 3) * 8192, goff);
-    if (kt + 1 < nt64) att_mask_tile(BM, kt + 1, g * 4 + qq, fq * 16 + fr);
     const LAS unsigned char* MTb = (const LAS unsigned char*)(BM + MT_OFFW) + (kt & 1) * 2048;
     f32x4 cq[2][4];
     {
@@ -1038,18 +1099,31 @@
         for (int sub = 0; sub < 4; ++sub) { const int krw = sub * 16 + fr; const int rp = kv_rowpos(krw, g) * 128;
             Ak[sub][0] = *(const LAS bf16x8*)(Kb + rp + 16 * (fq ^ kv_sw(krw))); Ak[sub][1] = *(const LAS bf16x8*)(Kb + rp + 16 * ((4 + fq) ^ kv_sw(krw)));
             Am[sub] = *(const LAS bf16x8*)(MTb + krw * 32 + 16 * (fq & 1)); }
+        if (kt + 1 < nt64) att_mask_tile(BM, kt + 1, g * 4 + qq, fq * 16 + fr);
+        if (kt + 3 < nt64) att_dma(ST + ((kt + 3) & 3) * 32768 + ldsw, kt0 + (size_t)(kt + 3) * 8192, vt0 + (size_t)(kt + 3) * 8192, goff);
+        float bvn[2][4][4];
+        if (!FAR) {
+            int li[2][4][4];
+#pragma unroll
+            for (int nt = 0; nt < 2; ++nt)
+#pragma unroll
+                for (int sub = 0; sub < 4; ++sub)
+#pragma unroll
+                    for (int r = 0; r < 4; ++r) { const int dd = qb * 16 + 4 * qq + 2 * nt + (fr >> 3) - (kt * 64 + sub * 16 + 4 * fq) - r; li[nt][sub][r] = (int)LUT[dd < 0 ? 0 : dd]; }
+#pragma unroll
+            for (int nt = 0; nt < 2; ++nt)
+#pragma unroll
+                for (int sub = 0; sub < 4; ++sub)
+#pragma unroll
+                    for (int r = 0; r < 4; ++r) bvn[nt][sub][r] = BIAS[li[nt][sub][r] * 16 + head] - m0h;
+        }
 #pragma unroll
         for (int nt = 0; nt < 2; ++nt) {
-            const int ql = 4 * qq + 2 * nt + (fr >> 3);
 #pragma unroll
             for (int sub = 0; sub < 4; ++sub) {
                 f32x4 cin;
 #pragma unroll
-                for (int r = 0; r < 4; ++r) {
-                    float bv = bias_far;
-                    if (!FAR) { const int dd = qb * 16 + ql - (kt * 64 + sub * 16 + 4 * fq) - r; bv = BIAS[(int)LUT[dd < 0 ? 0 : dd] * 16 + head]; asm volatile("" : "+v"(bv)); bv -= m0h; }
-                    cin[r] = bv;
-                }
+                for (int r = 0; r < 4; ++r) cin[r] = FAR ? bias_far : bvn[nt][sub][r];
                 cq[nt][sub] = __builtin_amdgcn_mfma_f32_16x16x32_bf16(Am[sub], Bmk[nt], cin, 0, 0, 0);
                 cq[nt][sub] = __builtin_amdgcn_mfma_f32_16x16x32_bf16(Ak[sub][0], Bq[nt][0], cq[nt][sub], 0, 0, 0);
             }
@@ -1089,7 +1163,10 @@
 constexpr int Q_P2P_ = MP / 256, Q_PCH_ = NB * 16, Q_P2S_ = 8, Q_PA1_ = 56, Q_SAT_ = DB, Q_SCH_ = DB * 2, Q_PAT_ = NB * (SEQ / 16), Q_SG_ = 2 * (NZ / 256);
 constexpr int QB_PCH_ = Q_P2P_, QB_P2S_ = QB_PCH_ + Q_PCH_, QB_PA1_ = QB_P2S_ + Q_P2S_, QB_SAT_ = QB_PA1_ + Q_PA1_, QB_SCH_ = QB_SAT_ + Q_SAT_, QB_PA2_ = QB_SCH_ + Q_SCH_, Q_TOTAL_ = QB_PA2_ + Q_PAT_ - Q_PA1_;
 __device__ __forceinline__ int q_pa_index(int it) { return (it >= QB_PA1_ && it < QB_SAT_) ? it - QB_PA1_ : ((it >= QB_PA2_ && it < Q_TOTAL_) ? it - QB_PA2_ + Q_PA1_ : -1); }
+constexpr int CW_SDONE = 1600  , CW_PIECEQ = 1664  ;
+constexpr int CW_MGP = 2048  , CW_MGS = 3072  ;
 constexpr int CW_P1A = 1024, CW_P1B = 1088, CW_P2P = 1152, CW_P2S = 1216, CW_P1X = 1280  ;
+constexpr int L_WIS = 157248;
 constexpr int QI_PITCH = 1040;
 __device__ __forceinline__ void attn_prompt_item(Frame& F, const Args& a, int b, int qb, int rep, int staged, unsigned* qctr) {
     int tidv = FTID(F); asm volatile("" : "+v"(tidv));
@@ -1126,7 +1203,7 @@
           for (int hh = 0; hh < 8; ++hh) { Aq[hh][0] = *(const bf16x8*)(zq + hh * 64); Aq[hh][1] = *(const bf16x8*)(zq + hh * 64 + 32); } }
         float wi[4][8];
 #pragma unroll
-        for (int r = 0; r < 4; ++r) { const v4u w = *(const v4u*)(Z + (qrow0 + 4 * fq + r) * NZ + C_WI);
+        for (int r = 0; r < 4; ++r) { v4u w; if (staged) w = *(const LAS v4u*)(F.lds + L_WIS + (4 * fq + r) * 16); else w = *(const v4u*)(Z + (qrow0 + 4 * fq + r) * NZ + C_WI);
             const float sc = 0.04419417382f;
             wi[r][0] = bf_lo(w.x) * sc; wi[r][1] = bf_hi(w.x) * sc; wi[r][2] = bf_lo(w.y) * sc; wi[r][3] = bf_hi(w.y) * sc;
             wi[r][4] = bf_lo(w.z) * sc; wi[r][5] = bf_hi(w.z) * sc; wi[r][6] = bf_lo(w.w) * sc; wi[r][7] = bf_hi(w.w) * sc; }
@@ -1166,9 +1243,14 @@
         for (int i = 0; i < 32; ++i) { u0[i] = 0u; u1[i] = 0u; }
         if (!all) {
 #pragma unroll
-            for (int i = 0; i < 32; ++i) if ((i >> 3) < nb) { const int idx = lane + 64 * i;
-                float x0 = S[q0 * SROW + idx], x1 = S[(q0 + 1) * SROW + idx]; asm volatile("" : "+v"(x0), "+v"(x1));
-                u0[i] = idx < n0 ? sortable(x0) : 0u; u1[i] = idx < n1 ? sortable(x1) : 0u; }
+            for (int blk = 0; blk < 4; ++blk) if (blk < nb) {
+                float x0[8], x1[8];
+#pragma unroll
+                for (int j = 0; j < 8; ++j) { const int idx = lane + 64 * (8 * blk + j); x0[j] = S[q0 * SROW + idx]; x1[j] = S[(q0 + 1) * SROW + idx]; }
+                asm volatile("" : "+v"(x0[0]), "+v"(x0[1]), "+v"(x0[2]), "+v"(x0[3]), "+v"(x0[4]), "+v"(x0[5]), "+v"(x0[6]), "+v"(x0[7]), "+v"(x1[0]), "+v"(x1[1]), "+v"(x1[2]), "+v"(x1[3]), "+v"(x1[4]), "+v"(x1[5]), "+v"(x1[6]), "+v"(x1[7]));
+#pragma unroll
+                for (int j = 0; j < 8; ++j) { const int i = 8 * blk + j, idx = lane + 64 * i; u0[i] = idx < n0 ? sortable(x0[j]) : 0u; u1[i] = idx < n1 ? sortable(x1[j]) : 0u; }
+            }
         }
         LDS_WAIT(); __builtin_amdgcn_s_barrier(); asm volatile("" ::: "memory");
 #pragma unroll
@@ -1279,7 +1361,8 @@
             const int nx = q_pa_index((int)F.MISC[1]);
             if (nx >= 0) { const size_t nrow = (size_t)(nx & 7) * SEQ + (size_t)((SEQ / 16 - 1) - (nx >> 3)) * 16 + 2 * wave;
 #pragma unroll
-                for (int i = 0; i < 2; ++i) __builtin_amdgcn_global_load_lds((const unsigned*)(Z + (nrow + i) * NZ + C_QI + lane * 8), (LAS unsigned*)(F.lds + L_HIST + (2 * wave + i) * QI_PITCH), 16, 0, 0); }
+                for (int i = 0; i < 2; ++i) glds16_asm(Z + (nrow + i) * NZ + C_QI + lane * 8, (unsigned)__builtin_amdgcn_readfirstlane((int)(unsigned)(size_t)(F.lds + L_HIST + (2 * wave + i) * QI_PITCH)));
+                if (wave == 0 && lane < 16) glds16_asm(Z + (nrow + lane) * NZ + C_WI, (unsigned)__builtin_amdgcn_readfirstlane((int)(unsigned)(size_t)(F.lds + L_WIS))); }
         }
         int nfar = (qb * 16 - 113 - 63 + 64) >> 6; nfar = nfar < 0 ? 0 : (nfar > nt64 ? nt64 : nfar);
         if (!((PROBE_AT & 4) && rep == 1)) {
@@ -1323,6 +1406,7 @@
     __syncthreads();
     asm volatile("" ::: "memory");
 }
+template <bool MERGE> __device__ __forceinline__ void sample_rows_piece(Frame& F, const Args& a, int p);
 __device__ __forceinline__ void p3_queue(Frame& F, const Args& a, int rep) {
     { const int tid0 = FTID(F);
     { LAS float* BIAS = (LAS float*)(F.lds + L_BIAS); LAS unsigned char* LUT = (LAS unsigned char*)(F.lds + L_LUT);
@@ -1341,6 +1425,7 @@
     }
     unsigned* qctr = (unsigned*)(F.ctl + CW_QUEUE + 64 * rep);
     unsigned* p1b = (unsigned*)(F.ctl + CW_P1B); unsigned* p2p = (unsigned*)(F.ctl + CW_P2P); unsigned* p2s = (unsigned*)(F.ctl + CW_P2S);
+    unsigned* sdone = (unsigned*)(F.ctl + CW_SDONE);
     int okp = 0, oks = 0;
     int pf = -1, staged = 0;
     for (;;) {
@@ -1361,12 +1446,25 @@
                 dep_wait<false>(F, p1b, Q_SG_);
                 p2_rows(a, MP + 64 * j, MP + 64 * j + 64, NB + 16 * j, NB + 16 * j + 16, F.wave, NWAVES, FLANE());
                 dep_signal<false>(F, p2s); } }
-        else if (it >= QB_SAT_ && it < QB_SCH_) { if (sub & 2) { if (!oks) { dep_wait<false>(F, p2s, Q_P2S_); oks = 1; } attn_item<true>(F, a, it - QB_SAT_, 0, rep); } }
-        else if (it >= QB_SCH_ && it < QB_PA2_) { const int k = it - QB_SCH_; if (sub & 8) { if (!oks) { dep_wait<false>(F, p2s, Q_P2S_); oks = 1; } sample_chain_item(F, a, k >> 1, k & 1); } }
+        else if (it >= QB_SAT_ && it < QB_SCH_) { if (sub & 2) { if (!oks) { dep_wait<false>(F, p2s, Q_P2S_); oks = 1; } attn_item<true>(F, a, it - QB_SAT_, 0, rep); if (rep == 0) dep_signal<false>(F, sdone); } }
+        else if (it >= QB_SCH_ && it < QB_PA2_) { const int k = it - QB_SCH_; if (sub & 8) { if (!oks) { dep_wait<false>(F, p2s, Q_P2S_); oks = 1; } sample_chain_item(F, a, k >> 1, k & 1); if (rep == 0) dep_signal<false>(F, sdone); } }
         else { const int k = q_pa_index(it);
             if (sub & 4) { if (!okp) { dep_wait<false>(F, p2p, Q_P2P_); okp = 1; }
                 attn_prompt_item(F, a, k & 7, (SEQ / 16 - 1) - (k >> 3), rep, st, qctr);
                 pf = (int)F.MISC[1]; staged = q_pa_index(pf) >= 0 ? 1 : 0; } }
+    }
+    if (rep == 0) {
+        unsigned* pq = (unsigned*)(F.ctl + CW_PIECEQ); int first = 1;
+        for (;;) {
+            __syncthreads();
+            if (FTID(F) == 0) F.MISC[0] = __hip_atomic_fetch_add(pq, 1u, RLX_AGENT);
+            __syncthreads();
+            const int p = __builtin_amdgcn_readfirstlane((int)F.MISC[0]);
+            if (p >= 256) break;
+            if (first) { dep_wait<false>(F, sdone, (unsigned)(Q_SAT_ + Q_SCH_)); first = 0; }
+            sample_rows_piece<true>(F, a, p);
+            dep_signal<false>(F, (unsigned*)(F.ctl + CW_MGS + 16 * (p >> 4)));
+        }
     }
 }
 
@@ -1410,7 +1508,7 @@
     if (MERGE) {
         const bf16* zr = (const bf16*)(a.ws + WS_Z) + (size_t)(r0 + row) * NZ + c0 + c4;
         const f32x4 ga = up4(*(const v2u*)(zr + C_GA)), gb = up4(*(const v2u*)(zr + C_GB));
-        *(v2u*)((bf16*)(a.ws + WS_MG) + (size_t)(r0 + row) * D + c0 + c4) = dn4(s0 * ga + s1 * gb);
+        ST_AGENT64((bf16*)(a.ws + WS_MG) + (size_t)(r0 + row) * D + c0 + c4, dn4(s0 * ga + s1 * gb));
     } else {
         const f32x4 xv = *(const f32x4*)(a.in[I_XS] + (size_t)(r0 - MP + row) * D + c0 + c4);
         *(f32x4*)(a.out + O_Y + (size_t)(r0 + row) * D + c0 + c4) = xv + s0 + s1;
@@ -1457,15 +1555,18 @@
         pg8::Gemm g{(const bf16*)(ws + WS_OAB), (const bf16*)(ws + WS_WPAB), MP, D, D, 2 * D, 2 * D, (const bf16*)(ws + WS_OAB) + D, (const bf16*)(ws + WS_WPAB) + D}; pg8::TwoHalfOrder S; S.init(MP, D, F.G, (int)blockIdx.x);
         EpiMerge E{(const bf16*)(ws + WS_Z), (bf16*)(ws + WS_MG)};
         pg8::gemm_phase<EpiMerge, pg8::TwoHalfOrder>(F.lds + RING_OFF, g, S, E, F.wave);
-        for (int p = blockIdx.x; p < 256; p += F.G) sample_rows_piece<true>(F, args, p);
-        if ((IN(4) && IN(6)) || rep + 1 < REPS(4)) GRID_BAR();
+        {
+            asm volatile("s_waitcnt vmcnt(0)" ::: "memory"); __syncthreads();
+            if (FTID(F) == 0) { pg8::Unit u; for (int i = 0; S.next(2 * i, u); ++i) (void)xb_add((unsigned*)(F.ctl + CW_MGP) + 16 * u.pm, 1u); } }
+        if (rep + 1 < REPS(4)) GRID_BAR();
     }
     for (int rep = 0; rep < REPS(6); ++rep)
     if (IN(6)) {
-        pg8::Gemm g{(const bf16*)(ws + WS_MG), (const bf16*)(ws + WS_WOUT), MP, D, D, D, D, nullptr, nullptr}; pg8::StaticOrder S; S.init(MP, D, F.G, (int)blockIdx.x);
+        pg8::Gemm g{(const bf16*)(ws + WS_MG), (const bf16*)(ws + WS_WOUT), MP, D, D, D, D, nullptr, nullptr}; pg8::WaitStatic S; S.init(MP, D, F.G, (int)blockIdx.x);
+        S.ctr = (unsigned*)(F.ctl + CW_MGP); S.wave = F.wave; S.target = (unsigned)(D / 256) * (unsigned)REPS(4);
         EpiOut E{args.in[I_XP], args.in[I_XS], args.out + O_Y};
-        pg8::gemm_phase<EpiOut, pg8::StaticOrder>(F.lds + RING_OFF, g, S, E, F.wave);
-        for (int p = blockIdx.x; p < 256; p += F.G) sample_rows_piece<false>(F, args, p);
+        pg8::gemm_phase<EpiOut, pg8::WaitStatic>(F.lds + RING_OFF, g, S, E, F.wave);
+        for (int p = blockIdx.x; p < 256; p += F.G) { dep_wait<false>(F, (unsigned*)(F.ctl + CW_MGS + 16 * (p >> 4)), 16u * (unsigned)REPS(4)); sample_rows_piece<false>(F, args, p); }
         if (rep + 1 < REPS(6)) GRID_BAR();
     }
 #undef IN
```

Result: faster. 889.9 us (-5.7%).
